# Optimization experiments

Measured on AMD Instinct MI355X. Metric: run time of the kernel, lower is better.

The kernel has to match this reference:

```python
"""One inference step (2 trunk layers) of a hybrid decoder: interleaved GLA (layer 0) / HGRN2 (layer 1) token mixers,
each layer wrapped in a macaron pair of half-step SwiGLU FFNs, followed by a gated per-layer input embedding.
Pre-RMSNorm before every sub-layer, plain residual adds, one final RMSNorm.

Inputs:
  x_prompt   (BATCH, SEQ, D_MODEL)          new sequences, positions 0..SEQ-1, zero initial state
  x_sample   (DEC_BATCH, DEC_SEQ, D_MODEL)  new tokens at positions PAST_LEN..PAST_LEN+DEC_SEQ-1
  state_gla  (N_GLA, DEC_BATCH, GLA_HEADS, GLA_DK, GLA_DV)      GLA recurrent matrix state per GLA layer
  state_hgrn (N_HGRN, DEC_BATCH, HGRN_HEADS, HGRN_DF, HGRN_DI)  HGRN2 expanded state per HGRN2 layer
  p_prompt   (DEPTH, BATCH, SEQ, PLE_DIM), p_sample (DEPTH, DEC_BATCH, DEC_SEQ, PLE_DIM)  per-layer input embeddings
  then all weights.
Returns the tuple
  (y_prompt        (BATCH, SEQ, D_MODEL),
   y_sample        (DEC_BATCH, DEC_SEQ, D_MODEL),
   new_gla_prompt  (N_GLA, BATCH, GLA_HEADS, GLA_DK, GLA_DV),
   new_gla_sample  (N_GLA, DEC_BATCH, GLA_HEADS, GLA_DK, GLA_DV),
   new_hgrn_prompt (N_HGRN, BATCH, HGRN_HEADS, HGRN_DF, HGRN_DI),
   new_hgrn_sample (N_HGRN, DEC_BATCH, HGRN_HEADS, HGRN_DF, HGRN_DI))
"""
import jax, jax.numpy as jnp
from jax import lax
import numpy as np

D_MODEL = 1024
BATCH = 8
SEQ = 2048
DEPTH = 2
DEC_BATCH = 128
DEC_SEQ = 4

N_MIXERS = 2
N_GLA = (DEPTH + 1) // 2
N_HGRN = DEPTH // 2
CHUNK = 64
GLA_HEADS = 4
GLA_KEY_DIM = D_MODEL // 2
GLA_VAL_DIM = D_MODEL
GLA_DK = GLA_KEY_DIM // GLA_HEADS
GLA_DV = GLA_VAL_DIM // GLA_HEADS
GLA_GATE_RANK = 16
GLA_GATE_NORM = 16.0
HGRN_EXPAND = 128
HGRN_HEADS = D_MODEL // HGRN_EXPAND
HGRN_F_DIM = D_MODEL
HGRN_I_DIM = D_MODEL
HGRN_DF = HGRN_F_DIM // HGRN_HEADS
HGRN_DI = HGRN_I_DIM // HGRN_HEADS
D_FF = 2816
PLE_DIM = 256
RMS_EPS = 1e-6


def rms_norm(x, w):
    xf = x.astype(jnp.float32)
    y = xf * lax.rsqrt(jnp.mean(xf * xf, axis=-1, keepdims=True) + RMS_EPS)
    return (y * w.astype(jnp.float32)).astype(x.dtype)


def swiglu(h, w_gu, w_down):
    gate, up = jnp.split(h @ w_gu, 2, axis=-1)
    return (jax.nn.silu(gate) * up) @ w_down


def chunked_gated_linear_recurrence(q, k, v, g, s0, scale):
    '''S_t = diag(exp(g_t)) S_{t-1} + k_t^T v_t ; o_t = scale * q_t S_t  (per-token, inclusive of t).
    q, k, g: (B, T, H, K); v: (B, T, H, V); s0: (B, H, K, V). Chunks of length c are a blocking
    device only: intra-chunk terms use the exact masked pairwise decay, so every token reads
    exactly the state after its own update. Returns o (B, T, H, V) and final state (B, H, K, V).'''
    B, T, H, K = q.shape
    V = v.shape[-1]
    c = min(CHUNK, T)
    n = -(-T // c)
    pad = n * c - T
    f32 = jnp.float32
    q, k, v, g = (a.astype(f32) for a in (q, k, v, g))
    if pad:
        pw = ((0, 0), (0, pad), (0, 0), (0, 0))
        q, k, v, g = (jnp.pad(a, pw) for a in (q, k, v, g))
    to_chunks = lambda a: jnp.moveaxis(a.reshape(B, n, c, H, a.shape[-1]), 1, 0)
    mask = jnp.tril(jnp.ones((c, c), dtype=bool))[None, :, :, None, None]

    def step(S, inp):
        qc, kc, vc, gc = inp
        b = jnp.cumsum(gc, axis=1)
        rel = b[:, :, None] - b[:, None, :]
        decay = jnp.exp(jnp.where(mask, rel, -jnp.inf))
        attn = jnp.einsum('bthk,bshk,btshk->bhts', qc, kc, decay) * scale
        o_intra = jnp.einsum('bhts,bshv->bthv', attn, vc)
        o_inter = jnp.einsum('bthk,bhkv->bthv', qc * jnp.exp(b), S) * scale
        b_last = b[:, -1]
        k_dec = kc * jnp.exp(b_last[:, None] - b)
        S_new = S * jnp.exp(b_last)[..., None] + jnp.einsum('bshk,bshv->bhkv', k_dec, vc)
        return S_new, o_intra + o_inter

    S, o = lax.scan(step, s0.astype(f32), (to_chunks(q), to_chunks(k), to_chunks(v), to_chunks(g)))
    o = jnp.moveaxis(o, 0, 1).reshape(B, n * c, H, V)[:, :T]
    return o, S.astype(s0.dtype)


def gla_mixer(u, w_in, w_gk_up, b_gk, gn, w_out, s0):
    B, T, _ = u.shape
    z = u @ w_in
    cuts = np.cumsum([GLA_KEY_DIM, GLA_KEY_DIM, GLA_VAL_DIM, GLA_VAL_DIM]).tolist()
    q, k, v, g, r = jnp.split(z, cuts, axis=-1)
    gk = jax.nn.log_sigmoid((r @ w_gk_up + b_gk).astype(jnp.float32)) / GLA_GATE_NORM
    heads = lambda a, d: a.reshape(B, T, GLA_HEADS, d)
    o, s = chunked_gated_linear_recurrence(heads(q, GLA_DK), heads(k, GLA_DK), heads(v, GLA_DV),
                                           heads(gk, GLA_DK), s0, GLA_DK ** -0.5)
    o = rms_norm(o.astype(u.dtype), gn) * jax.nn.silu(heads(g, GLA_DV))
    return o.reshape(B, T, GLA_VAL_DIM) @ w_out, s


def hgrn2_mixer(u, w_in, gn, w_out, lb, s0):
    B, T, _ = u.shape
    z = u @ w_in
    cuts = [HGRN_F_DIM, 2 * HGRN_F_DIM, 2 * HGRN_F_DIM + HGRN_I_DIM]
    q, f, i, g = jnp.split(z, cuts, axis=-1)
    q = jax.nn.silu(q)
    f = f.astype(jnp.float32)
    log_f = jnp.logaddexp(jnp.log(lb), jnp.log1p(-lb) + jax.nn.log_sigmoid(f))
    k = (1.0 - lb) * jax.nn.sigmoid(-f)
    heads = lambda a, d: a.reshape(B, T, HGRN_HEADS, d)
    o, s = chunked_gated_linear_recurrence(heads(q, HGRN_DF), heads(k, HGRN_DF), heads(i, HGRN_DI),
                                           heads(log_f, HGRN_DF), s0, 1.0)
    o = rms_norm(o.astype(u.dtype), gn) * jax.nn.silu(heads(g, HGRN_DI))
    return o.reshape(B, T, HGRN_I_DIM) @ w_out, s


def trunk(x, p, st_gla, st_hgrn, ffn1_norm, ffn1_w_gu, ffn1_w_down, mix_norm,
          gla_w_in, gla_w_gk_up, gla_b_gk, gla_gn, gla_w_out,
          hgrn_w_in, hgrn_gn, hgrn_w_out, hgrn_lower_bounds,
          ffn2_norm, ffn2_w_gu, ffn2_w_down, ple_norm, ple_w_gate, ple_w_proj, final_norm):
    lbs = jax.nn.softmax(hgrn_lower_bounds.astype(jnp.float32), axis=0)
    lbs = jnp.cumsum(lbs, axis=0) - lbs[0]
    new_gla, new_hgrn = [], []
    h = x
    for li in range(DEPTH):
        h = h + 0.5 * swiglu(rms_norm(h, ffn1_norm[li]), ffn1_w_gu[li], ffn1_w_down[li])
        u = rms_norm(h, mix_norm[li])
        j = li // N_MIXERS
        if li % N_MIXERS == 0:
            m, s = gla_mixer(u, gla_w_in[j], gla_w_gk_up[j], gla_b_gk[j], gla_gn[j], gla_w_out[j], st_gla[j])
            new_gla.append(s)
        else:
            m, s = hgrn2_mixer(u, hgrn_w_in[j], hgrn_gn[j], hgrn_w_out[j], lbs[li], st_hgrn[j])
            new_hgrn.append(s)
        h = h + m
        h = h + 0.5 * swiglu(rms_norm(h, ffn2_norm[li]), ffn2_w_gu[li], ffn2_w_down[li])
        gate = jax.nn.sigmoid(rms_norm(h, ple_norm[li]) @ ple_w_gate[li])
        h = h + gate * (p[li] @ ple_w_proj[li])
    return rms_norm(h, final_norm), jnp.stack(new_gla), jnp.stack(new_hgrn)


def setup_inputs(seed: int = 0) -> dict:
    key = jax.random.key(seed)
    ks = iter(jax.random.split(key, 40))
    nrm = lambda shape, scale: jax.random.normal(next(ks), shape, jnp.float32) * scale
    gain = lambda shape: 1.0 + nrm(shape, 0.02)
    D = D_MODEL
    gla_in_w = 2 * GLA_KEY_DIM + 2 * GLA_VAL_DIM + GLA_GATE_RANK
    hgrn_in_w = 2 * HGRN_F_DIM + 2 * HGRN_I_DIM
    return {
        'x_prompt': nrm((BATCH, SEQ, D), 1.0),
        'x_sample': nrm((DEC_BATCH, DEC_SEQ, D), 1.0),
        'state_gla': nrm((N_GLA, DEC_BATCH, GLA_HEADS, GLA_DK, GLA_DV), 0.5),
        'state_hgrn': nrm((N_HGRN, DEC_BATCH, HGRN_HEADS, HGRN_DF, HGRN_DI), 0.5),
        'p_prompt': nrm((DEPTH, BATCH, SEQ, PLE_DIM), 1.0),
        'p_sample': nrm((DEPTH, DEC_BATCH, DEC_SEQ, PLE_DIM), 1.0),
        'ffn1_norm': gain((DEPTH, D)),
        'ffn1_w_gu': nrm((DEPTH, D, 2 * D_FF), D ** -0.5),
        'ffn1_w_down': nrm((DEPTH, D_FF, D), D_FF ** -0.5),
        'mix_norm': gain((DEPTH, D)),
        'gla_w_in': nrm((N_GLA, D, gla_in_w), D ** -0.5),
        'gla_w_gk_up': nrm((N_GLA, GLA_GATE_RANK, GLA_KEY_DIM), GLA_GATE_RANK ** -0.5),
        'gla_b_gk': nrm((N_GLA, GLA_KEY_DIM), 0.1),
        'gla_gn': gain((N_GLA, GLA_DV)),
        'gla_w_out': nrm((N_GLA, GLA_VAL_DIM, D), GLA_VAL_DIM ** -0.5),
        'hgrn_w_in': nrm((N_HGRN, D, hgrn_in_w), D ** -0.5),
        'hgrn_gn': gain((N_HGRN, HGRN_DI)),
        'hgrn_w_out': nrm((N_HGRN, HGRN_I_DIM, D), HGRN_I_DIM ** -0.5),
        'hgrn_lower_bounds': nrm((DEPTH, HGRN_F_DIM), 0.1),
        'ffn2_norm': gain((DEPTH, D)),
        'ffn2_w_gu': nrm((DEPTH, D, 2 * D_FF), D ** -0.5),
        'ffn2_w_down': nrm((DEPTH, D_FF, D), D_FF ** -0.5),
        'ple_norm': gain((DEPTH, D)),
        'ple_w_gate': nrm((DEPTH, D, D), D ** -0.5),
        'ple_w_proj': nrm((DEPTH, PLE_DIM, D), PLE_DIM ** -0.5),
        'final_norm': gain((D,)),
    }


def reference(x_prompt, x_sample, state_gla, state_hgrn, p_prompt, p_sample,
              ffn1_norm, ffn1_w_gu, ffn1_w_down, mix_norm,
              gla_w_in, gla_w_gk_up, gla_b_gk, gla_gn, gla_w_out,
              hgrn_w_in, hgrn_gn, hgrn_w_out, hgrn_lower_bounds,
              ffn2_norm, ffn2_w_gu, ffn2_w_down, ple_norm, ple_w_gate, ple_w_proj, final_norm):
    weights = (ffn1_norm, ffn1_w_gu, ffn1_w_down, mix_norm,
               gla_w_in, gla_w_gk_up, gla_b_gk, gla_gn, gla_w_out,
               hgrn_w_in, hgrn_gn, hgrn_w_out, hgrn_lower_bounds,
               ffn2_norm, ffn2_w_gu, ffn2_w_down, ple_norm, ple_w_gate, ple_w_proj, final_norm)
    bp = x_prompt.shape[0]
    zero_gla = jnp.zeros((N_GLA, bp, GLA_HEADS, GLA_DK, GLA_DV), jnp.float32)
    zero_hgrn = jnp.zeros((N_HGRN, bp, HGRN_HEADS, HGRN_DF, HGRN_DI), jnp.float32)
    y_prompt, gla_prompt, hgrn_prompt = trunk(x_prompt, p_prompt, zero_gla, zero_hgrn, *weights)
    y_sample, gla_sample, hgrn_sample = trunk(x_sample, p_sample, state_gla, state_hgrn, *weights)
    return (y_prompt, y_sample, gla_prompt, gla_sample, hgrn_prompt, hgrn_sample)
```

## Files before the change

### kernel.hip

```cpp
#include <hip/hip_runtime.h>
#include <cstdio>
#include <cstdint>
#ifndef MK_N_LAUNCHES
#define MK_N_LAUNCHES 1
#endif
#ifndef PROBE_MODE
#define PROBE_MODE 0
#endif
#ifndef EXTRA_SYNCS
#define EXTRA_SYNCS 0
#endif
namespace pg8 {
#define PG8_LAS __attribute__((address_space(3)))
typedef unsigned short bf16_t;
typedef short bf16x8 __attribute__((ext_vector_type(8)));
typedef float f32x4 __attribute__((ext_vector_type(4)));
typedef unsigned u32x4 __attribute__((ext_vector_type(4)));
constexpr int BM = 256, BK = 64, HALF = 128, HTB = HALF * BK * 2  , STAGE_BYTES = 8 * HTB, NXCD = 8, WGM = 8;

__host__ __device__ __forceinline__ int lds_byte(int r, int c) { const int st = (r >> 4) * 2 + (c >> 5), rr = r & 15, cc = c & 31, ob = rr * 64 + cc * 2; return st * 1024 + (ob ^ (((ob >> 9) & 1) << 5)); }
__host__ __device__ __forceinline__ void stage_rc(int b, int& R, int& C) { const int st = b / 1024, sb = b % 1024, swz = sb ^ (((sb >> 9) & 1) << 5); R = (st >> 1) * 16 + swz / 64; C = (st & 1) * 32 + (swz % 64) / 2; }
__host__ __device__ __forceinline__ int perm32(int rho) { const int n = rho >> 4, i = rho & 15; return 8 * (i >> 2) + 4 * n + (i & 3); }

struct Unit { int pm, pn; };
struct Gemm { const bf16_t* A; const bf16_t* Bt; int M, N, K; };

struct StaticOrder {
    int nM, nN, nwg, G, c;
    __host__ __device__ void init(int M, int N, int G_, int c_) { nM = M / BM; nN = N / BM; nwg = nM * nN; G = G_; c = c_; }
    __host__ __device__ bool next(int i, Unit& u) const {
        const long L = (long)i * G + c; if (L >= nwg) return false;
        int wgid = (int)L; { const int q = nwg / NXCD, r = nwg % NXCD, xcd = wgid % NXCD, off = wgid / NXCD; wgid = (xcd < r ? xcd * (q + 1) : r * (q + 1) + (xcd - r) * q) + off; }
        const int nig = WGM * nN, gid = wgid / nig, fm = gid * WGM, gsz = (nM - fm) < WGM ? (nM - fm) : WGM;
        u.pm = fm + ((wgid % nig) % gsz); u.pn = (wgid % nig) / gsz; return true;
    }
    __device__ __forceinline__ void a_ready(const Unit&) const {}
    __device__ __forceinline__ void done(const Unit&) const {}
};

__device__ __forceinline__ unsigned cvt_pk_bf16(float lo, float hi) { unsigned r; asm volatile("v_cvt_pk_bf16_f32 %0, %1, %2" : "=v"(r) : "v"(lo), "v"(hi)); return r; }
typedef float f32x2 __attribute__((ext_vector_type(2)));
typedef unsigned u32x2 __attribute__((ext_vector_type(2)));
__device__ __forceinline__ float row_scale(const float* rs, int row) {
    const f32x4* p = (const f32x4*)(rs + (size_t)row * 16);
    const f32x4 a = p[0], b = p[1], c = p[2], d = p[3];
    const float s = ((a[0] + a[1]) + (a[2] + a[3])) + ((b[0] + b[1]) + (b[2] + b[3])) + ((c[0] + c[1]) + (c[2] + c[3])) + ((d[0] + d[1]) + (d[2] + d[3]));
    return rsqrtf(s * (1.0f / 1024.0f) + 1e-6f);
}
__device__ __forceinline__ float sigm(float x) { return __builtin_amdgcn_rcpf(1.0f + __expf(-x)); }
struct EpiSwiglu {
    static constexpr bool PERM = true, AFTER_DRAIN = false;
    bf16_t* O; int ldc; const float* rs;
    __device__ __forceinline__ void operator()(const f32x4 (&acc)[2][2][4][2], const Unit& u, int wr, int wc, int fr_, int fq_) const {
        int ln_ = fr_ + 16 * fq_; asm volatile("" : "+v"(ln_)); const int fr = ln_ & 15, fq = ln_ >> 4;
        const int row0 = u.pm * BM + wr * 64 + fr, col0 = u.pn * HALF + wc * 32 + 8 * fq;
#pragma unroll
        for (int ai = 0; ai < 2; ++ai)
#pragma unroll
            for (int m = 0; m < 4; ++m) { const int row = row0 + ai * HALF + m * 16; const float s = row_scale(rs, row);
                float o[8];
#pragma unroll
                for (int n = 0; n < 2; ++n)
#pragma unroll
                    for (int i = 0; i < 4; ++i) { const float g = acc[ai][0][m][n][i] * s, up = acc[ai][1][m][n][i] * s; o[n * 4 + i] = g * sigm(g) * up; }
                u32x4 w; w.x = cvt_pk_bf16(o[0], o[1]); w.y = cvt_pk_bf16(o[2], o[3]); w.z = cvt_pk_bf16(o[4], o[5]); w.w = cvt_pk_bf16(o[6], o[7]);
                *(u32x4*)(O + (size_t)row * ldc + col0) = w; }
    }
};
struct EpiZ {
    static constexpr bool PERM = true, AFTER_DRAIN = false;
    bf16_t* Z; int ldz; const float* rs; float* R; int r_tile;
    __device__ __forceinline__ void operator()(const f32x4 (&acc)[2][2][4][2], const Unit& u, int wr, int wc, int fr_, int fq_) const {
        int ln_ = fr_ + 16 * fq_; asm volatile("" : "+v"(ln_)); const int fr = ln_ & 15, fq = ln_ >> 4;
        const int row0 = u.pm * BM + wr * 64 + fr, col0 = u.pn * BM + wc * 32 + 8 * fq;
        if (u.pn == r_tile) {
            if (wc == 0 && fq < 2) {
#pragma unroll
                for (int ai = 0; ai < 2; ++ai)
#pragma unroll
                    for (int m = 0; m < 4; ++m) { const int row = row0 + ai * HALF + m * 16; const float s = row_scale(rs, row);
#pragma unroll
                        for (int n = 0; n < 2; ++n) *(f32x4*)(R + (size_t)row * 16 + 8 * fq + 4 * n) = acc[ai][0][m][n] * s; }
            }
            return;
        }
#pragma unroll
        for (int ai = 0; ai < 2; ++ai)
#pragma unroll
            for (int m = 0; m < 4; ++m) { const int row = row0 + ai * HALF + m * 16; const float s = row_scale(rs, row);
#pragma unroll
                for (int bj = 0; bj < 2; ++bj) { const f32x4 v0 = acc[ai][bj][m][0] * s, v1 = acc[ai][bj][m][1] * s;
                    u32x4 w; w.x = cvt_pk_bf16(v0[0], v0[1]); w.y = cvt_pk_bf16(v0[2], v0[3]); w.z = cvt_pk_bf16(v1[0], v1[1]); w.w = cvt_pk_bf16(v1[2], v1[3]);
                    *(u32x4*)(Z + (size_t)row * ldz + col0 + bj * HALF) = w; } }
    }
};
struct EpiResid {
    static constexpr bool PERM = false, AFTER_DRAIN = false;
    float* h; bf16_t* hb; float* rs_out; float alpha;
    __device__ __forceinline__ void operator()(const f32x4 (&acc)[2][2][4][2], const Unit& u, int wr, int wc, int fr_, int fq_) const {
        int ln_ = fr_ + 16 * fq_; asm volatile("" : "+v"(ln_)); const int fr = ln_ & 15, fq = ln_ >> 4;
        const int row0 = u.pm * BM + wr * 64 + fr, col0 = u.pn * BM + wc * 32 + 4 * fq;
#pragma unroll
        for (int ai = 0; ai < 2; ++ai)
#pragma unroll
            for (int m = 0; m < 4; ++m) { const int row = row0 + ai * HALF + m * 16; float ss = 0.f;
#pragma unroll
                for (int bj = 0; bj < 2; ++bj)
#pragma unroll
                    for (int n = 0; n < 2; ++n) { const size_t off = (size_t)row * 1024 + col0 + bj * HALF + n * 16;
                        const f32x4 o = *(const f32x4*)(h + off) + acc[ai][bj][m][n] * alpha; *(f32x4*)(h + off) = o;
                        ss += (o[0] * o[0] + o[1] * o[1]) + (o[2] * o[2] + o[3] * o[3]);
                        u32x2 w; w.x = cvt_pk_bf16(o[0], o[1]); w.y = cvt_pk_bf16(o[2], o[3]); *(u32x2*)(hb + off) = w; }
                ss += __shfl_xor(ss, 16); ss += __shfl_xor(ss, 32);
                if (fq == 0) rs_out[(size_t)row * 16 + u.pn * 4 + wc] = ss; }
    }
};
struct EpiStoreF32 {
    static constexpr bool PERM = false, AFTER_DRAIN = false;
    float* O;
    __device__ __forceinline__ void operator()(const f32x4 (&acc)[2][2][4][2], const Unit& u, int wr, int wc, int fr_, int fq_) const {
        int ln_ = fr_ + 16 * fq_; asm volatile("" : "+v"(ln_)); const int fr = ln_ & 15, fq = ln_ >> 4;
        const int row0 = u.pm * BM + wr * 64 + fr, col0 = u.pn * BM + wc * 32 + 4 * fq;
#pragma unroll
        for (int ai = 0; ai < 2; ++ai)
#pragma unroll
            for (int m = 0; m < 4; ++m)
#pragma unroll
                for (int bj = 0; bj < 2; ++bj)
#pragma unroll
                    for (int n = 0; n < 2; ++n) *(f32x4*)(O + (size_t)(row0 + ai * HALF + m * 16) * 1024 + col0 + bj * HALF + n * 16) = acc[ai][bj][m][n];
    }
};
struct EpiPle {
    static constexpr bool PERM = false, AFTER_DRAIN = false;
    float* h; bf16_t* hb; const float* rs_in; float* rs_out; const float* pp;
    __device__ __forceinline__ void operator()(const f32x4 (&acc)[2][2][4][2], const Unit& u, int wr, int wc, int fr_, int fq_) const {
        int ln_ = fr_ + 16 * fq_; asm volatile("" : "+v"(ln_)); const int fr = ln_ & 15, fq = ln_ >> 4;
        const int row0 = u.pm * BM + wr * 64 + fr, col0 = u.pn * BM + wc * 32 + 4 * fq;
#pragma unroll
        for (int ai = 0; ai < 2; ++ai)
#pragma unroll
            for (int m = 0; m < 4; ++m) { const int row = row0 + ai * HALF + m * 16; const float s = row_scale(rs_in, row); float ss = 0.f;
#pragma unroll
                for (int bj = 0; bj < 2; ++bj)
#pragma unroll
                    for (int n = 0; n < 2; ++n) { const size_t off = (size_t)row * 1024 + col0 + bj * HALF + n * 16;
                        const f32x4 a = acc[ai][bj][m][n] * s, p = *(const f32x4*)(pp + off); f32x4 o = *(const f32x4*)(h + off);
                        o[0] += sigm(a[0]) * p[0]; o[1] += sigm(a[1]) * p[1]; o[2] += sigm(a[2]) * p[2]; o[3] += sigm(a[3]) * p[3];
                        *(f32x4*)(h + off) = o; ss += (o[0] * o[0] + o[1] * o[1]) + (o[2] * o[2] + o[3] * o[3]);
                        u32x2 w; w.x = cvt_pk_bf16(o[0], o[1]); w.y = cvt_pk_bf16(o[2], o[3]); *(u32x2*)(hb + off) = w; }
                ss += __shfl_xor(ss, 16); ss += __shfl_xor(ss, 32);
                if (fq == 0) rs_out[(size_t)row * 16 + u.pn * 4 + wc] = ss; }
    }
};
template <class Epi, class Sched, bool ALIGN_EPI = false, bool SP2 = false>
__device__ __forceinline__ void gemm_phase(PG8_LAS unsigned char* lds, const Gemm g, const Sched& S, const Epi& E, const int tid) {
    const int wid = __builtin_amdgcn_readfirstlane(tid >> 6), lane = tid & 63, wr = wid >> 2, wc = wid & 3, fr = lane & 15, fq = lane >> 4;
    const int K = g.K, nt = K / BK;
    unsigned voffA[2], voffB[2];
#pragma unroll
    for (int i = 0; i < 2; ++i) { int R, C; stage_rc(tid * 16 + i * 8192, R, C); const int Rb = Epi::PERM ? ((R & ~31) + perm32(R & 31)) : R;
        voffA[i] = (unsigned)(R * K + C) * 2u; voffB[i] = (unsigned)(Rb * K + C) * 2u; }
    const size_t kstep = (size_t)(BK * 2);
    const size_t hstep = (size_t)HALF * K * 2;
    const size_t tstep = 2 * hstep;
    const unsigned ldsw = (unsigned)wid * 1024u;
    const int aoff = lds_byte(wr * 64 + fr, fq * 8), boff = lds_byte(wc * 32 + fr, fq * 8);
#define PG8_SA(b, h) (((b) * 2 + (h)) * HTB)
#define PG8_SB(b, h) ((4 + (b) * 2 + (h)) * HTB)
#define PG8_STAGE(bufoff, gbase, voff) do { _Pragma("unroll") for (int _i = 0; _i < 2; ++_i) \
        __builtin_amdgcn_global_load_lds((const unsigned*)((const char*)(gbase) + (voff)[_i]), (PG8_LAS unsigned*)(lds + (bufoff) + ldsw + _i * 8192), 16, 0, 0); } while (0)
#define PG8_LDA(dst, b, h) do { _Pragma("unroll") for (int m = 0; m < 4; ++m) _Pragma("unroll") for (int k = 0; k < 2; ++k) dst[m][k] = *(const PG8_LAS bf16x8*)(lds + PG8_SA(b, h) + aoff + m * 2048 + k * 1024); } while (0)
#define PG8_LDB(dst, b, h) do { _Pragma("unroll") for (int n = 0; n < 2; ++n) _Pragma("unroll") for (int k = 0; k < 2; ++k) dst[n][k] = *(const PG8_LAS bf16x8*)(lds + PG8_SB(b, h) + boff + n * 2048 + k * 1024); } while (0)
#define PG8_MMA(ai, bj, At, Bt) do { __builtin_amdgcn_s_setprio(1); _Pragma("unroll") for (int m = 0; m < 4; ++m) _Pragma("unroll") for (int n = 0; n < 2; ++n) _Pragma("unroll") for (int k = 0; k < 2; ++k) \
        acc[ai][bj][m][n] = __builtin_amdgcn_mfma_f32_16x16x32_bf16(Bt[n][k], At[m][k], acc[ai][bj][m][n], 0, 0, 0); __builtin_amdgcn_s_setprio(0); } while (0)
#define PG8_WAIT_V(n) asm volatile("s_waitcnt vmcnt(" #n ")" ::: "memory")
#define PG8_WAIT_L(n) asm volatile("s_waitcnt lgkmcnt(" #n ")" ::: "memory")
#define PG8_BAR __builtin_amdgcn_s_barrier()
#define PG8_SCHED __builtin_amdgcn_sched_barrier(0)
    Unit cur, nxt; int ui = 0;
    if (!S.next(0, cur)) return;
    f32x4 acc[2][2][4][2];
#pragma unroll
    for (int a = 0; a < 2; ++a)
#pragma unroll
        for (int b = 0; b < 2; ++b)
#pragma unroll
            for (int m = 0; m < 4; ++m)
#pragma unroll
                for (int n = 0; n < 2; ++n) acc[a][b][m][n] = (f32x4){0.f, 0.f, 0.f, 0.f};
    bf16x8 At[4][2], B0[2][2], B1[2][2];
    const char* cA = (const char*)g.A + (size_t)cur.pm * tstep; const char* cB = (const char*)g.Bt + (size_t)cur.pn * tstep;
    S.a_ready(cur);
    if constexpr (SP2) {
        PG8_STAGE(PG8_SB(0, 0), cB, voffB); PG8_STAGE(PG8_SB(0, 1), cB + hstep, voffB); PG8_STAGE(PG8_SA(0, 0), cA, voffA); PG8_STAGE(PG8_SA(0, 1), cA + hstep, voffA);
        if (wr == 1) PG8_BAR;
        PG8_WAIT_V(2); PG8_BAR;
        PG8_STAGE(PG8_SB(1, 0), cB + kstep, voffB); PG8_STAGE(PG8_SA(1, 0), cA + kstep, voffA); PG8_STAGE(PG8_SB(1, 1), cB + hstep + kstep, voffB);
        PG8_WAIT_V(6); PG8_BAR;
    } else {
        PG8_STAGE(PG8_SB(0, 0), cB, voffB); PG8_STAGE(PG8_SA(0, 0), cA, voffA); PG8_STAGE(PG8_SB(0, 1), cB + hstep, voffB); PG8_STAGE(PG8_SA(0, 1), cA + hstep, voffA);
        if (wr == 1) PG8_BAR;
        PG8_WAIT_V(4); PG8_BAR;
        PG8_STAGE(PG8_SB(1, 0), cB + kstep, voffB); PG8_STAGE(PG8_SA(1, 0), cA + kstep, voffA); PG8_STAGE(PG8_SB(1, 1), cB + hstep + kstep, voffB);
        PG8_WAIT_V(6); PG8_BAR;
    }
    for (;;) {
        const bool has_next = S.next(ui + 1, nxt);
        const char* nA = has_next ? (const char*)g.A + (size_t)nxt.pm * tstep : cA; const char* nB = has_next ? (const char*)g.Bt + (size_t)nxt.pn * tstep : cB;
        for (int t = 0; t < nt; t += 2) {
            const bool last = (t == nt - 2);
            const char* a1 = cA + (size_t)(t + 1) * kstep;
            const char* a2 = last ? nA : cA + (size_t)(t + 2) * kstep; const char* b2 = last ? nB : cB + (size_t)(t + 2) * kstep;
            const char* a3 = a2 + kstep; const char* b3 = b2 + kstep;
            if (last && has_next) S.a_ready(nxt);
            if constexpr (SP2) {
            PG8_LDB(B0, 0, 0); PG8_LDB(B1, 0, 1); PG8_SCHED; PG8_LDA(At, 0, 0); PG8_STAGE(PG8_SA(1, 1), a1 + hstep, voffA);
            PG8_WAIT_V(8); PG8_WAIT_L(0); PG8_BAR; PG8_MMA(0, 0, At, B0); PG8_MMA(0, 1, At, B1); PG8_BAR; PG8_SCHED;
            PG8_LDA(At, 0, 1); PG8_STAGE(PG8_SB(0, 0), b2, voffB); PG8_STAGE(PG8_SB(0, 1), b2 + hstep, voffB); PG8_STAGE(PG8_SA(0, 0), a2, voffA);
            PG8_WAIT_V(8); PG8_WAIT_L(0); PG8_BAR; PG8_MMA(1, 0, At, B0); PG8_MMA(1, 1, At, B1); PG8_BAR; PG8_SCHED;
            PG8_LDB(B0, 1, 0); PG8_LDB(B1, 1, 1); PG8_SCHED; PG8_LDA(At, 1, 0); PG8_STAGE(PG8_SA(0, 1), a2 + hstep, voffA);
            PG8_WAIT_V(8); PG8_WAIT_L(0); PG8_BAR; PG8_MMA(0, 0, At, B0); PG8_MMA(0, 1, At, B1); PG8_BAR; PG8_SCHED;
            PG8_LDA(At, 1, 1); PG8_STAGE(PG8_SB(1, 0), b3, voffB); PG8_STAGE(PG8_SB(1, 1), b3 + hstep, voffB); PG8_STAGE(PG8_SA(1, 0), a3, voffA);
            PG8_WAIT_V(8); PG8_WAIT_L(0); PG8_BAR; PG8_MMA(1, 0, At, B0); PG8_MMA(1, 1, At, B1); PG8_BAR; PG8_SCHED;
            } else {
            PG8_LDB(B0, 0, 0); PG8_SCHED; PG8_LDA(At, 0, 0); PG8_STAGE(PG8_SA(1, 1), a1 + hstep, voffA);
            PG8_WAIT_L(8); PG8_BAR; PG8_WAIT_L(0); PG8_MMA(0, 0, At, B0); PG8_BAR; PG8_SCHED;
            PG8_LDB(B1, 0, 1); PG8_STAGE(PG8_SB(0, 0), b2, voffB);
            PG8_BAR; PG8_WAIT_L(0); PG8_MMA(0, 1, At, B1); PG8_BAR;
            PG8_LDA(At, 0, 1); PG8_STAGE(PG8_SA(0, 0), a2, voffA);
            PG8_BAR; PG8_WAIT_L(0); PG8_MMA(1, 0, At, B0); PG8_BAR; PG8_SCHED;
            PG8_STAGE(PG8_SB(0, 1), b2 + hstep, voffB);
            PG8_WAIT_V(6); PG8_BAR; PG8_MMA(1, 1, At, B1); PG8_BAR;
            PG8_LDB(B0, 1, 0); PG8_SCHED; PG8_LDA(At, 1, 0); PG8_STAGE(PG8_SA(0, 1), a2 + hstep, voffA);
            PG8_WAIT_L(8); PG8_BAR; PG8_WAIT_L(0); PG8_MMA(0, 0, At, B0); PG8_BAR; PG8_SCHED;
            PG8_LDB(B1, 1, 1); PG8_STAGE(PG8_SB(1, 0), b3, voffB);
            PG8_BAR; PG8_WAIT_L(0); PG8_MMA(0, 1, At, B1); PG8_BAR;
            PG8_LDA(At, 1, 1); PG8_STAGE(PG8_SA(1, 0), a3, voffA);
            PG8_BAR; PG8_WAIT_L(0); PG8_MMA(1, 0, At, B0); PG8_BAR; PG8_SCHED;
            PG8_STAGE(PG8_SB(1, 1), b3 + hstep, voffB);
            PG8_WAIT_V(6); PG8_BAR; PG8_MMA(1, 1, At, B1); PG8_BAR;
            }
        }
        if constexpr (ALIGN_EPI) { if (wr == 0) PG8_BAR; }
        if constexpr (!Epi::AFTER_DRAIN) { E(acc, cur, wr, wc, fr, fq); S.done(cur); }
        if (!has_next) break;
#pragma unroll
        for (int a = 0; a < 2; ++a)
#pragma unroll
            for (int b = 0; b < 2; ++b)
#pragma unroll
                for (int m = 0; m < 4; ++m)
#pragma unroll
                    for (int n = 0; n < 2; ++n) acc[a][b][m][n] = (f32x4){0.f, 0.f, 0.f, 0.f};
        cur = nxt; cA = nA; cB = nB; ++ui;
        if constexpr (ALIGN_EPI) { if (wr == 1) PG8_BAR; }
    }
    PG8_WAIT_V(0);
    if constexpr (!ALIGN_EPI) { if (wr == 0) PG8_BAR; }
    PG8_BAR;
    if constexpr (Epi::AFTER_DRAIN) { E.fused(acc, cur, wr, wc, fr, fq, lds, wid, lane); S.done(cur); }
#undef PG8_SA
#undef PG8_SB
#undef PG8_STAGE
#undef PG8_LDA
#undef PG8_LDB
#undef PG8_MMA
#undef PG8_WAIT_V
#undef PG8_WAIT_L
#undef PG8_BAR
#undef PG8_SCHED
}
}
#include <hip/hip_cooperative_groups.h>
namespace cg = cooperative_groups;
#define LAS __attribute__((address_space(3)))
typedef unsigned short bf16;
typedef float f32x4 __attribute__((ext_vector_type(4)));
typedef short bf16x8 __attribute__((ext_vector_type(8)));
typedef unsigned v4u __attribute__((ext_vector_type(4)));
typedef unsigned v2u __attribute__((ext_vector_type(2)));
constexpr int D = 1024, NPR = 16384, NSM = 512, M = NPR + NSM, SEQ = 2048, NB = 8, DB = 128, FF = 2816, PLE = 256, NCH = 32;
constexpr int NWAVES = 8, LDS_BYTES = 147456, NPH = 22;
constexpr size_t WGU_SZ = (size_t)5632 * 1024 * 2, WDN_SZ = (size_t)1024 * 2816 * 2, WSQ_SZ = (size_t)1024 * 1024 * 2, WPP_SZ = (size_t)1024 * 256 * 2;
constexpr size_t OFF_WGU = 0, OFF_WDN = OFF_WGU + 4 * WGU_SZ, OFF_WGIN = OFF_WDN + 4 * WDN_SZ, OFF_WHIN = OFF_WGIN + (size_t)3328 * 1024 * 2,
    OFF_WOUT = OFF_WHIN + (size_t)4096 * 1024 * 2, OFF_WPG = OFF_WOUT + 2 * WSQ_SZ, OFF_WPP = OFF_WPG + 2 * WSQ_SZ, OFF_HB = OFF_WPP + 2 * WPP_SZ;
constexpr size_t HB_SZ = (size_t)M * 1024 * 2;
constexpr size_t OFF_BIG = OFF_HB + 2 * HB_SZ, OFF_PB = OFF_BIG + (size_t)M * 4096 * 2, PB_SZ = (size_t)M * 256 * 2, OFF_AB = OFF_PB + 2 * PB_SZ,
    OFF_DB = OFF_AB + (size_t)2048 * 4096 * 2, OFF_RS = OFF_DB + (size_t)2048 * 128 * 4, RS_SZ = (size_t)M * 16 * 4, OFF_R = OFF_RS + 2 * RS_SZ, WS_END = OFF_R + RS_SZ, OFF_CTL = WS_END, CTL_BYTES = 16384, WS_TOTAL = OFF_CTL + CTL_BYTES;
constexpr size_t OUT_YS = (size_t)NPR * D, OUT_GP = (size_t)M * D, OUT_GS = OUT_GP + 1048576, OUT_HP = OUT_GS + 16777216, OUT_HS = OUT_HP + 1048576, OUT_END = OUT_HS + 16777216;

__device__ __forceinline__ float bf2f(unsigned short u) { return __uint_as_float((unsigned)u << 16); }
__device__ __forceinline__ float bflo(unsigned u) { return __uint_as_float(u << 16); }
__device__ __forceinline__ float bfhi(unsigned u) { return __uint_as_float(u & 0xffff0000u); }
__device__ __forceinline__ unsigned pk2(float lo, float hi) { return pg8::cvt_pk_bf16(lo, hi); }
__device__ __forceinline__ float sigm(float x) { return __builtin_amdgcn_rcpf(1.0f + __expf(-x)); }
__device__ __forceinline__ float logsig(float x) { return fminf(x, 0.f) - __logf(1.0f + __expf(-fabsf(x))); }
__device__ __forceinline__ float wave_sum(float v) {
#pragma unroll
    for (int o = 1; o < 64; o <<= 1) v += __shfl_xor(v, o);
    return v;
}
#define LDS_WAIT() asm volatile("s_waitcnt lgkmcnt(0)" ::: "memory")

__device__ __forceinline__ void tr_item(const float* W, int Nsrc, int K, bf16* WT, const float* sk, int item, int nblk, int mode, int nvalid, LAS float* scr, int lane) {
    const int kb = item / nblk, nb = item % nblk, k0 = 64 * kb, n0 = 32 * nb;
    int src0 = n0, valid = 32;
    if (mode == 1) { const int pn = n0 >> 8, within = n0 & 255, half = within >> 7, j = within & 127; src0 = half * FF + 128 * pn + j; }
    if (mode == 2) { valid = nvalid - n0; valid = valid < 0 ? 0 : (valid > 32 ? 32 : valid); }
    const int c = lane & 31;
#pragma unroll
    for (int i = 0; i < 32; ++i) { const int kk = 2 * i + (lane >> 5); float v = 0.f; if (c < valid) v = W[(size_t)(k0 + kk) * Nsrc + src0 + c]; if (sk) v *= sk[k0 + kk]; scr[kk * 33 + c] = v; }
    LDS_WAIT();
    const int ch = lane & 7;
#pragma unroll
    for (int j = 0; j < 4; ++j) { const int n = (lane >> 3) + 8 * j; const LAS float* s = scr + (8 * ch) * 33 + n;
        v4u o; o.x = pk2(s[0 * 33], s[1 * 33]); o.y = pk2(s[2 * 33], s[3 * 33]); o.z = pk2(s[4 * 33], s[5 * 33]); o.w = pk2(s[6 * 33], s[7 * 33]);
        *(v4u*)(WT + (size_t)(n0 + n) * K + k0 + 8 * ch) = o; }
    LDS_WAIT();
}
struct Args { const float* in[26]; float* out; unsigned char* ws; int ph_lo, ph_hi; };
typedef const Args __attribute__((address_space(4))) CArgs;

__device__ __forceinline__ void prologue(CArgs* a, unsigned char* ws, float* outp, LAS unsigned char* lds, int tid, int bid, int G) {
    const int lane = tid & 63, wave = tid >> 6;
    LAS float* scr = (LAS float*)(lds + wave * 16384);
    const int gw = bid * NWAVES + wave, NGW = G * NWAVES;
    constexpr int I_GU = 16 * 176, I_DN = 44 * 32, I_GIN = 16 * 104, I_HIN = 16 * 128, I_SQ = 16 * 32, I_PP = 4 * 32;
    constexpr int NITEMS = 4 * I_GU + 4 * I_DN + I_GIN + I_HIN + 4 * I_SQ + 2 * I_PP;
    for (int it = gw; it < NITEMS; it += NGW) {
        int r = it;
        if (r < 4 * I_GU) { const int q = r / I_GU, li = q >> 1, f = q & 1; r -= q * I_GU;
            tr_item((f ? a->in[20] : a->in[7]) + (size_t)li * 1024 * 5632, 5632, 1024, (bf16*)(ws + OFF_WGU + q * WGU_SZ), (f ? a->in[19] : a->in[6]) + li * 1024, r, 176, 1, 0, scr, lane); continue; }
        r -= 4 * I_GU;
        if (r < 4 * I_DN) { const int q = r / I_DN, li = q >> 1, f = q & 1; r -= q * I_DN;
            tr_item((f ? a->in[21] : a->in[8]) + (size_t)li * 2816 * 1024, 1024, 2816, (bf16*)(ws + OFF_WDN + q * WDN_SZ), nullptr, r, 32, 0, 0, scr, lane); continue; }
        r -= 4 * I_DN;
        if (r < I_GIN) { tr_item(a->in[10], 3088, 1024, (bf16*)(ws + OFF_WGIN), a->in[9], r, 104, 2, 3088, scr, lane); continue; }
        r -= I_GIN;
        if (r < I_HIN) { tr_item(a->in[15], 4096, 1024, (bf16*)(ws + OFF_WHIN), a->in[9] + 1024, r, 128, 0, 0, scr, lane); continue; }
        r -= I_HIN;
        if (r < I_SQ) { tr_item(a->in[14], 1024, 1024, (bf16*)(ws + OFF_WOUT), nullptr, r, 32, 0, 0, scr, lane); continue; }
        r -= I_SQ;
        if (r < I_SQ) { tr_item(a->in[17], 1024, 1024, (bf16*)(ws + OFF_WOUT + WSQ_SZ), nullptr, r, 32, 0, 0, scr, lane); continue; }
        r -= I_SQ;
        if (r < 2 * I_SQ) { const int li = r / I_SQ; r -= li * I_SQ;
            tr_item(a->in[23] + (size_t)li * 1024 * 1024, 1024, 1024, (bf16*)(ws + OFF_WPG + li * WSQ_SZ), a->in[22] + li * 1024, r, 32, 0, 0, scr, lane); continue; }
        r -= 2 * I_SQ;
        { const int li = r / I_PP; r -= li * I_PP;
            tr_item(a->in[24] + (size_t)li * 256 * 1024, 1024, 256, (bf16*)(ws + OFF_WPP + li * WPP_SZ), nullptr, r, 32, 0, 0, scr, lane); }
    }
    bf16* hb = (bf16*)(ws + OFF_HB); float* rs = (float*)(ws + OFF_RS);
    for (int m = gw; m < M; m += NGW) {
        const float* xr = m < NPR ? a->in[0] + (size_t)m * D : a->in[1] + (size_t)(m - NPR) * D;
        float ss = 0.f;
#pragma unroll
        for (int j = 0; j < 4; ++j) { const f32x4 v = *((const f32x4*)xr + lane + 64 * j); ss += (v[0] * v[0] + v[1] * v[1]) + (v[2] * v[2] + v[3] * v[3]);
            *((f32x4*)(outp + (size_t)m * D) + lane + 64 * j) = v; v2u w; w.x = pk2(v[0], v[1]); w.y = pk2(v[2], v[3]); *((v2u*)(hb + (size_t)m * D) + lane + 64 * j) = w; }
        ss = wave_sum(ss);
        if (lane < 16) rs[(size_t)m * 16 + lane] = lane == 0 ? ss : 0.f;
    }
    const int gt = bid * (NWAVES * 64) + tid, NGT = G * NWAVES * 64;
    for (int e = gt; e < 2 * M * 32; e += NGT) { const int li = e / (M * 32), rem = e % (M * 32), m = rem >> 5, c8 = (rem & 31) * 8;
        const float* src = m < NPR ? a->in[4] + ((size_t)li * NPR + m) * 256 + c8 : a->in[5] + ((size_t)li * NSM + (m - NPR)) * 256 + c8;
        const f32x4 v0 = *(const f32x4*)src, v1 = *(const f32x4*)(src + 4);
        v4u w; w.x = pk2(v0[0], v0[1]); w.y = pk2(v0[2], v0[3]); w.z = pk2(v1[0], v1[1]); w.w = pk2(v1[2], v1[3]);
        *(v4u*)((bf16*)(ws + OFF_PB + li * PB_SZ) + (size_t)m * 256 + c8) = w; }
}
template <bool HG> struct MX {
    static constexpr int H = HG ? 8 : 4, DV = HG ? 128 : 256, LDZ = HG ? 4096 : 3328, KC = HG ? 1024 : 512, VC = HG ? 2048 : 1024, GC = HG ? 3072 : 2048, VR = DV / 64, NVG = DV / 16, NVR = DV / 64;
    static constexpr float scale = HG ? 1.0f : 0.08838834764831845f;
};
template <bool HG> __device__ __forceinline__ void prep_phase(LAS unsigned char* lds, bf16* Z, const float* R, const float* wup, const float* bgk, const float* lowb, bf16* AB, float* DBUF, int tid, int bid, int G) {
    typedef MX<HG> C; constexpr int H = C::H, DV = C::DV, LDZ = C::LDZ, KC = C::KC, VC = C::VC, VR = C::VR, VP = DV + 8, QP = 136;
    LAS float* gl = (LAS float*)lds; LAS float* segs = (LAS float*)(lds + 32768);
    LAS bf16* qe_s = (LAS bf16*)(lds + 34816); LAS bf16* kn_s = (LAS bf16*)(lds + 52224); LAS bf16* kd_s = (LAS bf16*)(lds + 69632); LAS bf16* v_s = (LAS bf16*)(lds + 87040);
    const int t = tid >> 3, cs = tid & 7, j0 = cs * 16, lane = tid & 63, w = tid >> 6;
    for (int unit = bid; unit < NB * H * NCH; unit += G) {
        const int n = unit % NCH, bh = unit / NCH, h = bh % H, b = bh / H;
        const size_t tok0 = (size_t)b * SEQ + 64 * n, m = tok0 + t;
        __syncthreads();
        float lbc[16];
        {
            float g[16];
            if constexpr (!HG) {
                f32x4 r4[4];
#pragma unroll
                for (int i = 0; i < 4; ++i) r4[i] = *(const f32x4*)(R + m * 16 + 4 * i);
#pragma unroll
                for (int q = 0; q < 4; ++q) { const f32x4 bv = *(const f32x4*)(bgk + h * 128 + j0 + 4 * q); g[4 * q] = bv[0]; g[4 * q + 1] = bv[1]; g[4 * q + 2] = bv[2]; g[4 * q + 3] = bv[3]; }
#pragma unroll
                for (int i = 0; i < 16; ++i) { const float ri = r4[i >> 2][i & 3]; const float* wp = wup + i * 512 + h * 128 + j0;
#pragma unroll
                    for (int q = 0; q < 4; ++q) { const f32x4 wv = *(const f32x4*)(wp + 4 * q); g[4 * q] += ri * wv[0]; g[4 * q + 1] += ri * wv[1]; g[4 * q + 2] += ri * wv[2]; g[4 * q + 3] += ri * wv[3]; } }
#pragma unroll
                for (int jj = 0; jj < 16; ++jj) { g[jj] = logsig(g[jj]) * (1.0f / 16.0f); lbc[jj] = 0.f; }
            } else {
                const v4u f0 = *(const v4u*)(Z + m * LDZ + KC + h * 128 + j0), f1 = *(const v4u*)(Z + m * LDZ + KC + h * 128 + j0 + 8);
                const unsigned fw[8] = {f0.x, f0.y, f0.z, f0.w, f1.x, f1.y, f1.z, f1.w};
#pragma unroll
                for (int jj = 0; jj < 16; ++jj) { const float f = (jj & 1) ? bfhi(fw[jj >> 1]) : bflo(fw[jj >> 1]);
                    const float x0 = lowb[h * 128 + j0 + jj], x1 = lowb[1024 + h * 128 + j0 + jj];
                    const float a = logsig(x1 - x0), b2 = logsig(x0 - x1) + logsig(f), mx = fmaxf(a, b2);
                    g[jj] = mx + __logf(1.0f + __expf(-fabsf(a - b2))); lbc[jj] = sigm(x0 - x1); }
            }
#pragma unroll
            for (int q = 0; q < 4; ++q) *(LAS f32x4*)(gl + t * 128 + j0 + 4 * q) = (f32x4){g[4 * q], g[4 * q + 1], g[4 * q + 2], g[4 * q + 3]};
        }
        __syncthreads();
        {
            const int j = tid & 127, sg = tid >> 7; float acc = 0.f;
#pragma unroll
            for (int i = 0; i < 16; ++i) { acc += gl[(16 * sg + i) * 128 + j]; gl[(16 * sg + i) * 128 + j] = acc; }
            segs[sg * 128 + j] = acc;
            __syncthreads();
            float off = 0.f;
            for (int s2 = 0; s2 < sg; ++s2) off += segs[s2 * 128 + j];
            if (sg) {
#pragma unroll
                for (int i = 0; i < 16; ++i) gl[(16 * sg + i) * 128 + j] += off; }
        }
        __syncthreads();
        {
            bf16* qp = Z + m * LDZ + h * 128 + j0; const bf16* kp = Z + m * LDZ + KC + h * 128 + j0;
            const v4u q0 = *(const v4u*)qp, q1 = *(const v4u*)(qp + 8), k0 = *(const v4u*)kp, k1 = *(const v4u*)(kp + 8);
            const unsigned qw[8] = {q0.x, q0.y, q0.z, q0.w, q1.x, q1.y, q1.z, q1.w}, kw[8] = {k0.x, k0.y, k0.z, k0.w, k1.x, k1.y, k1.z, k1.w};
            float bb[16], bl[16];
#pragma unroll
            for (int q = 0; q < 4; ++q) { const f32x4 x = *(const LAS f32x4*)(gl + t * 128 + j0 + 4 * q), y = *(const LAS f32x4*)(gl + 63 * 128 + j0 + 4 * q);
                bb[4 * q] = x[0]; bb[4 * q + 1] = x[1]; bb[4 * q + 2] = x[2]; bb[4 * q + 3] = x[3]; bl[4 * q] = y[0]; bl[4 * q + 1] = y[1]; bl[4 * q + 2] = y[2]; bl[4 * q + 3] = y[3]; }
            float qe[16], kn[16], kd[16];
#pragma unroll
            for (int jj = 0; jj < 16; ++jj) { float qv = (jj & 1) ? bfhi(qw[jj >> 1]) : bflo(qw[jj >> 1]); float kv = (jj & 1) ? bfhi(kw[jj >> 1]) : bflo(kw[jj >> 1]);
                if constexpr (HG) { qv = qv * sigm(qv); kv = lbc[jj] * sigm(-kv); }
                qe[jj] = qv * __expf(bb[jj]) * C::scale; kn[jj] = kv * __expf(-bb[jj]); kd[jj] = kv * __expf(bl[jj] - bb[jj]); }
            v4u o0, o1;
            o0.x = pk2(qe[0], qe[1]); o0.y = pk2(qe[2], qe[3]); o0.z = pk2(qe[4], qe[5]); o0.w = pk2(qe[6], qe[7]); o1.x = pk2(qe[8], qe[9]); o1.y = pk2(qe[10], qe[11]); o1.z = pk2(qe[12], qe[13]); o1.w = pk2(qe[14], qe[15]);
            *(v4u*)qp = o0; *(v4u*)(qp + 8) = o1; *(LAS v4u*)(qe_s + t * QP + j0) = o0; *(LAS v4u*)(qe_s + t * QP + j0 + 8) = o1;
            o0.x = pk2(kn[0], kn[1]); o0.y = pk2(kn[2], kn[3]); o0.z = pk2(kn[4], kn[5]); o0.w = pk2(kn[6], kn[7]); o1.x = pk2(kn[8], kn[9]); o1.y = pk2(kn[10], kn[11]); o1.z = pk2(kn[12], kn[13]); o1.w = pk2(kn[14], kn[15]);
            *(LAS v4u*)(kn_s + t * QP + j0) = o0; *(LAS v4u*)(kn_s + t * QP + j0 + 8) = o1;
            o0.x = pk2(kd[0], kd[1]); o0.y = pk2(kd[2], kd[3]); o0.z = pk2(kd[4], kd[5]); o0.w = pk2(kd[6], kd[7]); o1.x = pk2(kd[8], kd[9]); o1.y = pk2(kd[10], kd[11]); o1.z = pk2(kd[12], kd[13]); o1.w = pk2(kd[14], kd[15]);
            *(LAS v4u*)(kd_s + t * QP + j0) = o0; *(LAS v4u*)(kd_s + t * QP + j0 + 8) = o1;
            if (t == 63) {
#pragma unroll
                for (int q = 0; q < 4; ++q) *(f32x4*)(DBUF + (size_t)unit * 128 + j0 + 4 * q) = (f32x4){__expf(bl[4 * q]), __expf(bl[4 * q + 1]), __expf(bl[4 * q + 2]), __expf(bl[4 * q + 3])}; }
            const bf16* vp = Z + m * LDZ + VC + h * DV + cs * (DV / 8);
#pragma unroll
            for (int q = 0; q < DV / 64; ++q) *(LAS v4u*)(v_s + t * VP + cs * (DV / 8) + 8 * q) = *(const v4u*)(vp + 8 * q);
        }
        __syncthreads();
        {
            const int r = lane & 15, quad = lane >> 4, tb = w >> 1;
#pragma unroll
            for (int e = 0; e < 2; ++e) { const int sb = 2 * (w & 1) + e; f32x4 c = {0.f, 0.f, 0.f, 0.f};
                if (sb <= tb) {
#pragma unroll
                    for (int ks = 0; ks < 4; ++ks) { const bf16x8 av = *(const LAS bf16x8*)(kn_s + (16 * sb + r) * QP + 32 * ks + 8 * quad), bv = *(const LAS bf16x8*)(qe_s + (16 * tb + r) * QP + 32 * ks + 8 * quad);
                        c = __builtin_amdgcn_mfma_f32_16x16x32_bf16(av, bv, c, 0, 0, 0); } }
                const int tc = 16 * tb + r, s0 = 16 * sb + 4 * quad;
                v2u o; o.x = pk2(s0 <= tc ? c[0] : 0.f, s0 + 1 <= tc ? c[1] : 0.f); o.y = pk2(s0 + 2 <= tc ? c[2] : 0.f, s0 + 3 <= tc ? c[3] : 0.f);
                *(v2u*)(AB + (size_t)unit * 4096 + tc * 64 + s0) = o; }
        }
        {
            const int j = tid >> 2, sq = tid & 3; unsigned pw[8];
#pragma unroll
            for (int i = 0; i < 8; ++i) pw[i] = (unsigned)kd_s[(16 * sq + 2 * i) * QP + j] | ((unsigned)kd_s[(16 * sq + 2 * i + 1) * QP + j] << 16);
            bf16* dst = Z + (tok0 + (j >> 1)) * LDZ + KC + h * 128 + (j & 1) * 64 + 16 * sq;
            *(v4u*)dst = (v4u){pw[0], pw[1], pw[2], pw[3]}; *(v4u*)(dst + 8) = (v4u){pw[4], pw[5], pw[6], pw[7]};
        }
        for (int c = tid; c < DV * 4; c += NWAVES * 64) { const int v = c >> 2, sq = c & 3; unsigned pw[8];
#pragma unroll
            for (int i = 0; i < 8; ++i) pw[i] = (unsigned)v_s[(16 * sq + 2 * i) * VP + v] | ((unsigned)v_s[(16 * sq + 2 * i + 1) * VP + v] << 16);
            bf16* dst = Z + (tok0 + v / VR) * LDZ + VC + h * DV + (v % VR) * 64 + 16 * sq;
            *(v4u*)dst = (v4u){pw[0], pw[1], pw[2], pw[3]}; *(v4u*)(dst + 8) = (v4u){pw[4], pw[5], pw[6], pw[7]}; }
    }
}
template <bool HG> __device__ __forceinline__ void scan_stream(const bf16* Z, const bf16* AB, const float* DBUF, bf16* O, float* Sout, int sid, int lane) {
    typedef MX<HG> C; constexpr int H = C::H, DV = C::DV, LDZ = C::LDZ, KC = C::KC, VC = C::VC, VR = C::VR, NVG = C::NVG;
    const int vg = sid % NVG, bh = sid / NVG, h = bh % H, b = bh / H, r = lane & 15, quad = lane >> 4;
    f32x4 S[8];
#pragma unroll
    for (int i = 0; i < 8; ++i) S[i] = (f32x4){0.f, 0.f, 0.f, 0.f};
    const int v = 16 * vg + r;
    for (int n = 0; n < NCH; ++n) {
        const int unit = bh * NCH + n; const size_t tok0 = (size_t)b * SEQ + 64 * n;
        const bf16* vtp = Z + (tok0 + v / VR) * LDZ + VC + h * DV + (v % VR) * 64 + 8 * quad;
        const bf16x8 vb0 = *(const bf16x8*)vtp, vb1 = *(const bf16x8*)(vtp + 32);
        v2u qlo[4][4], qhi[4][4]; bf16x8 af[4][2], kf[8][2]; f32x4 dv[8];
#pragma unroll
        for (int tb = 0; tb < 4; ++tb) { const bf16* qp = Z + (tok0 + 16 * tb + r) * LDZ + h * 128 + 4 * quad;
#pragma unroll
            for (int ks = 0; ks < 4; ++ks) { qlo[tb][ks] = *(const v2u*)(qp + 32 * ks); qhi[tb][ks] = *(const v2u*)(qp + 32 * ks + 16); }
            const bf16* ap = AB + (size_t)unit * 4096 + (16 * tb + r) * 64 + 8 * quad;
            af[tb][0] = *(const bf16x8*)ap; af[tb][1] = *(const bf16x8*)(ap + 32); }
        __builtin_amdgcn_sched_barrier(0);
        bf16x8 sb[4];
#pragma unroll
        for (int ks = 0; ks < 4; ++ks) { v4u p; p.x = pk2(S[2 * ks][0], S[2 * ks][1]); p.y = pk2(S[2 * ks][2], S[2 * ks][3]); p.z = pk2(S[2 * ks + 1][0], S[2 * ks + 1][1]); p.w = pk2(S[2 * ks + 1][2], S[2 * ks + 1][3]);
            sb[ks] = __builtin_bit_cast(bf16x8, p); }
        f32x4 o[4];
#pragma unroll
        for (int tb = 0; tb < 4; ++tb) { o[tb] = (f32x4){0.f, 0.f, 0.f, 0.f};
#pragma unroll
            for (int ks = 0; ks < 4; ++ks)
                o[tb] = __builtin_amdgcn_mfma_f32_16x16x32_bf16(__builtin_bit_cast(bf16x8, ((v4u){qlo[tb][ks].x, qlo[tb][ks].y, qhi[tb][ks].x, qhi[tb][ks].y})), sb[ks], o[tb], 0, 0, 0);
            o[tb] = __builtin_amdgcn_mfma_f32_16x16x32_bf16(af[tb][0], vb0, o[tb], 0, 0, 0);
            o[tb] = __builtin_amdgcn_mfma_f32_16x16x32_bf16(af[tb][1], vb1, o[tb], 0, 0, 0); }
        __builtin_amdgcn_sched_barrier(0);
#pragma unroll
        for (int kb = 0; kb < 8; ++kb) { const int k = 16 * kb + r; const bf16* kp = Z + (tok0 + (k >> 1)) * LDZ + KC + h * 128 + (k & 1) * 64 + 8 * quad;
            kf[kb][0] = *(const bf16x8*)kp; kf[kb][1] = *(const bf16x8*)(kp + 32); }
#pragma unroll
        for (int kb = 0; kb < 8; ++kb) dv[kb] = *(const f32x4*)(DBUF + (size_t)unit * 128 + 16 * kb + 4 * quad);
        __builtin_amdgcn_sched_barrier(0);
#pragma unroll
        for (int tb = 0; tb < 4; ++tb) { bf16* op = O + (tok0 + 16 * tb + 4 * quad) * 1024 + h * DV + 16 * vg + r;
            const unsigned p01 = pk2(o[tb][0], o[tb][1]), p23 = pk2(o[tb][2], o[tb][3]);
            op[0] = (bf16)(p01 & 0xffffu); op[1024] = (bf16)(p01 >> 16); op[2048] = (bf16)(p23 & 0xffffu); op[3072] = (bf16)(p23 >> 16); }
#pragma unroll
        for (int kb = 0; kb < 8; ++kb) { S[kb] = S[kb] * dv[kb];
            S[kb] = __builtin_amdgcn_mfma_f32_16x16x32_bf16(kf[kb][0], vb0, S[kb], 0, 0, 0);
            S[kb] = __builtin_amdgcn_mfma_f32_16x16x32_bf16(kf[kb][1], vb1, S[kb], 0, 0, 0); }
    }
#pragma unroll
    for (int kb = 0; kb < 8; ++kb)
#pragma unroll
        for (int j = 0; j < 4; ++j) Sout[((size_t)bh * 128 + 16 * kb + 4 * quad + j) * DV + v] = S[kb][j];
}
template <bool HG> __device__ __forceinline__ void sample_unit(LAS float* wl, const bf16* Z, const float* R, const float* wup, const float* bgk, const float* lowb, const float* S0, float* Sout, bf16* O, int u, int lane) {
    typedef MX<HG> C; constexpr int H = C::H, DV = C::DV, LDZ = C::LDZ, KC = C::KC, VC = C::VC, NVR = C::NVR;
    const int vr = u % NVR, bh = u / NVR, h = bh % H, b = bh / H; const size_t m0 = (size_t)NPR + 4 * b;
    float pa[10];
#pragma unroll
    for (int i = 0; i < 10; ++i) pa[i] = 0.f;
#pragma unroll
    for (int kk = 0; kk < 2; ++kk) { const int k = lane + 64 * kk, hk = h * 128 + k; float g[4], q[4], kv[4];
#pragma unroll
        for (int t = 0; t < 4; ++t) { const bf16* zr = Z + (m0 + t) * LDZ; q[t] = bf2f(zr[hk]); const float kz = bf2f(zr[KC + hk]);
            if constexpr (!HG) { float x = bgk[hk];
#pragma unroll
                for (int i = 0; i < 16; ++i) x += R[(m0 + t) * 16 + i] * wup[i * 512 + hk];
                g[t] = logsig(x) * (1.0f / 16.0f); kv[t] = kz;
            } else { const float x0 = lowb[hk], x1 = lowb[1024 + hk]; const float a = logsig(x1 - x0), b2 = logsig(x0 - x1) + logsig(kz), mx = fmaxf(a, b2);
                g[t] = mx + __logf(1.0f + __expf(-fabsf(a - b2))); kv[t] = sigm(x0 - x1) * sigm(-kz); q[t] = q[t] * sigm(q[t]); } }
        float bb[4]; bb[0] = g[0]; bb[1] = bb[0] + g[1]; bb[2] = bb[1] + g[2]; bb[3] = bb[2] + g[3];
        float qe[4], kn[4];
#pragma unroll
        for (int t = 0; t < 4; ++t) { qe[t] = q[t] * __expf(bb[t]) * C::scale; kn[t] = kv[t] * __expf(-bb[t]); wl[k * 12 + t] = qe[t]; wl[k * 12 + 4 + t] = kv[t] * __expf(bb[3] - bb[t]); }
        wl[k * 12 + 8] = __expf(bb[3]);
        int idx = 0;
#pragma unroll
        for (int t = 0; t < 4; ++t)
#pragma unroll
            for (int s = 0; s <= t; ++s) pa[idx++] += qe[t] * kn[s];
    }
#pragma unroll
    for (int i = 0; i < 10; ++i) pa[i] = wave_sum(pa[i]);
    float vv[4], o[4];
#pragma unroll
    for (int s = 0; s < 4; ++s) vv[s] = bf2f(Z[(m0 + s) * LDZ + VC + h * DV + 64 * vr + lane]);
    { int idx = 0;
#pragma unroll
        for (int t = 0; t < 4; ++t) { o[t] = 0.f;
#pragma unroll
            for (int s = 0; s <= t; ++s) o[t] += pa[idx++] * vv[s]; } }
    LDS_WAIT();
    const float* sp = S0 + ((size_t)bh * 128) * DV + 64 * vr + lane; float* dp = Sout + ((size_t)bh * 128) * DV + 64 * vr + lane;
#pragma unroll 8
    for (int k = 0; k < 128; ++k) { const float s0 = sp[(size_t)k * DV]; const f32x4 q4 = *(const LAS f32x4*)(wl + k * 12), k4 = *(const LAS f32x4*)(wl + k * 12 + 4); const float d = wl[k * 12 + 8];
        o[0] += q4[0] * s0; o[1] += q4[1] * s0; o[2] += q4[2] * s0; o[3] += q4[3] * s0;
        dp[(size_t)k * DV] = d * s0 + ((k4[0] * vv[0] + k4[1] * vv[1]) + (k4[2] * vv[2] + k4[3] * vv[3])); }
#pragma unroll
    for (int t = 0; t < 4; ++t) O[(m0 + t) * 1024 + h * DV + 64 * vr + lane] = (bf16)(pk2(o[t], 0.f) & 0xffffu);
    LDS_WAIT();
}
template <bool HG> __device__ __forceinline__ void gate_phase(const bf16* Z, bf16* O, const float* gn, int gw, int ngw, int lane) {
    typedef MX<HG> C; constexpr int H = C::H, DV = C::DV, LDZ = C::LDZ, GC = C::GC, E = DV / 64;
    for (int task = gw; task < M * H; task += ngw) { const int m = task / H, h = task % H;
        bf16* op = O + (size_t)m * 1024 + h * DV + E * lane; const bf16* gp = Z + (size_t)m * LDZ + GC + h * DV + E * lane;
        float x[E], g[E];
        if constexpr (E == 4) { const v2u xo = *(const v2u*)op, go = *(const v2u*)gp; x[0] = bflo(xo.x); x[1] = bfhi(xo.x); x[2] = bflo(xo.y); x[3] = bfhi(xo.y); g[0] = bflo(go.x); g[1] = bfhi(go.x); g[2] = bflo(go.y); g[3] = bfhi(go.y); }
        else { const unsigned xo = *(const unsigned*)op, go = *(const unsigned*)gp; x[0] = bflo(xo); x[1] = bfhi(xo); g[0] = bflo(go); g[1] = bfhi(go); }
        float ss = 0.f;
#pragma unroll
        for (int e = 0; e < E; ++e) ss += x[e] * x[e];
        ss = wave_sum(ss); const float rinv = rsqrtf(ss * (1.0f / DV) + 1e-6f);
        float y[E];
#pragma unroll
        for (int e = 0; e < E; ++e) y[e] = x[e] * rinv * gn[E * lane + e] * (g[e] * sigm(g[e]));
        if constexpr (E == 4) { v2u w; w.x = pk2(y[0], y[1]); w.y = pk2(y[2], y[3]); *(v2u*)op = w; } else { *(unsigned*)op = pk2(y[0], y[1]); }
    }
}
template <int NKS> __device__ __forceinline__ void mini_acc(f32x4 (&acc)[2][4], const bf16* ap, size_t lda, const bf16* bp, size_t ldb) {
#pragma unroll
    for (int c = 0; c < NKS; c += 4) {
        bf16x8 af[4][2], bfr[4][4];
#pragma unroll
        for (int ks = 0; ks < 4; ++ks) if (c + ks < NKS) {
#pragma unroll
            for (int rb = 0; rb < 2; ++rb) af[ks][rb] = *(const bf16x8*)(ap + (size_t)(16 * rb) * lda + 32 * (c + ks));
#pragma unroll
            for (int cb = 0; cb < 4; ++cb) bfr[ks][cb] = *(const bf16x8*)(bp + (size_t)(16 * cb) * ldb + 32 * (c + ks)); }
        __builtin_amdgcn_sched_barrier(0);
#pragma unroll
        for (int ks = 0; ks < 4; ++ks) if (c + ks < NKS) {
#pragma unroll
            for (int rb = 0; rb < 2; ++rb)
#pragma unroll
                for (int cb = 0; cb < 4; ++cb) acc[rb][cb] = __builtin_amdgcn_mfma_f32_16x16x32_bf16(bfr[ks][cb], af[ks][rb], acc[rb][cb], 0, 0, 0); }
        __builtin_amdgcn_sched_barrier(0);
    }
}
template <int MODE, int K> __device__ __forceinline__ void mini_gemm(LAS unsigned char* lds, const bf16* A, const bf16* Bt, const bf16* A2, const bf16* Bt2, float* h, bf16* hb_out, const float* rs_in, float* rs_out, float alpha, int tid, int bid, int G) {
    const int lane = tid & 63, w = tid >> 6, r = lane & 15, quad = lane >> 4;
    LAS float* P = (LAS float*)lds; LAS float* P2 = (LAS float*)(lds + 65536);
    for (int mt = bid; mt < 256; mt += G) {
        const int rt = mt >> 4, ct = mt & 15, row0 = NPR + 32 * rt, col0 = 64 * ct;
        f32x4 acc[2][4];
#pragma unroll
        for (int rb = 0; rb < 2; ++rb)
#pragma unroll
            for (int cb = 0; cb < 4; ++cb) acc[rb][cb] = (f32x4){0.f, 0.f, 0.f, 0.f};
        constexpr int KW = K / 8;
        mini_acc<KW / 32>(acc, A + (size_t)(row0 + r) * K + w * KW + 8 * quad, K, Bt + (size_t)(col0 + r) * K + w * KW + 8 * quad, K);
#pragma unroll
        for (int rb = 0; rb < 2; ++rb)
#pragma unroll
            for (int cb = 0; cb < 4; ++cb) *(LAS f32x4*)(P + (w * 32 + 16 * rb + r) * 64 + 16 * cb + 4 * quad) = acc[rb][cb];
        if constexpr (MODE == 1) {
#pragma unroll
            for (int rb = 0; rb < 2; ++rb)
#pragma unroll
                for (int cb = 0; cb < 4; ++cb) acc[rb][cb] = (f32x4){0.f, 0.f, 0.f, 0.f};
            mini_acc<1>(acc, A2 + (size_t)(row0 + r) * 256 + w * 32 + 8 * quad, 256, Bt2 + (size_t)(col0 + r) * 256 + w * 32 + 8 * quad, 256);
#pragma unroll
            for (int rb = 0; rb < 2; ++rb)
#pragma unroll
                for (int cb = 0; cb < 4; ++cb) *(LAS f32x4*)(P2 + (w * 32 + 16 * rb + r) * 64 + 16 * cb + 4 * quad) = acc[rb][cb];
        }
        __syncthreads();
        const int row = tid >> 4, c4 = (tid & 15) * 4; f32x4 v = {0.f, 0.f, 0.f, 0.f}, v2 = {0.f, 0.f, 0.f, 0.f};
#pragma unroll
        for (int ww = 0; ww < 8; ++ww) { v += *(const LAS f32x4*)(P + (ww * 32 + row) * 64 + c4); if constexpr (MODE == 1) v2 += *(const LAS f32x4*)(P2 + (ww * 32 + row) * 64 + c4); }
        const int grow = row0 + row; const size_t off = (size_t)grow * 1024 + col0 + c4;
        f32x4 o = *(const f32x4*)(h + off);
        if constexpr (MODE == 0) o += v * alpha;
        else { const float s = pg8::row_scale(rs_in, grow); o[0] += sigm(v[0] * s) * v2[0]; o[1] += sigm(v[1] * s) * v2[1]; o[2] += sigm(v[2] * s) * v2[2]; o[3] += sigm(v[3] * s) * v2[3]; }
        *(f32x4*)(h + off) = o; v2u pw; pw.x = pk2(o[0], o[1]); pw.y = pk2(o[2], o[3]); *(v2u*)(hb_out + off) = pw;
        float ss = (o[0] * o[0] + o[1] * o[1]) + (o[2] * o[2] + o[3] * o[3]);
        ss += __shfl_xor(ss, 1); ss += __shfl_xor(ss, 2); ss += __shfl_xor(ss, 4); ss += __shfl_xor(ss, 8);
        if ((tid & 15) == 0) rs_out[(size_t)grow * 16 + ct] = ss;
        __syncthreads();
    }
}
#define XB_TMO      128
#define XB_XCNT(j)  (256  + 64 * (j))
#define XB_XSUB(j)  (1280 + 64 * (j))
#define XB_XGEN(j)  (2304 + 64 * (j))
#define XB_TOP      3328
#define XB_TOPGEN   3392
#define XCD_BAR_WORDS 3456
#define XB_SPIN_CAP (1u << 18)

__device__ __forceinline__ unsigned xb_ld(unsigned* p)              { return __hip_atomic_load(p, __ATOMIC_RELAXED, __HIP_MEMORY_SCOPE_AGENT); }
__device__ __forceinline__ unsigned xb_add(unsigned* p, unsigned v) { return __hip_atomic_fetch_add(p, v, __ATOMIC_RELAXED, __HIP_MEMORY_SCOPE_AGENT); }
__device__ __forceinline__ unsigned xb_xcc_id() { return (unsigned)__builtin_amdgcn_s_getreg((3 << 11) | 20) & 0xFu; }
#define XB_SPIN(cond, bar) do { unsigned _sp = 0; while (cond) { __builtin_amdgcn_s_sleep(1); \
    if ((++_sp & 255u) == 0u) { if (xb_ld(&(bar)[XB_TMO])) break; if (_sp > XB_SPIN_CAP) { atomicAdd(&(bar)[XB_TMO], 1u); break; } } } } while (0)

struct XcdBarrier {
    unsigned* bar; unsigned x;
    volatile LAS unsigned* st;
};

__device__ __forceinline__ XcdBarrier xcd_barrier_post(unsigned* bar, volatile LAS unsigned* st) {
    XcdBarrier b; b.bar = bar; b.x = xb_xcc_id(); b.st = st;
    if (threadIdx.x == 0) (void)xb_add(&bar[XB_XCNT(b.x)], 1u);
    return b;
}
__device__ __forceinline__ void xcd_barrier_complete(unsigned* bar, unsigned x, unsigned& nloc, unsigned& nx) {
    const unsigned G = gridDim.x * gridDim.y * gridDim.z;
    unsigned sum, cnt, mine, sp = 0u;
    for (;;) {
        sum = 0u; cnt = 0u; mine = 0u;
#pragma unroll
        for (unsigned j = 0; j < 16; ++j) { const unsigned c = xb_ld(&bar[XB_XCNT(j)]); sum += c; cnt += (c > 0u) ? 1u : 0u; mine = (j == x) ? c : mine; }
        if (sum == G) break;
        __builtin_amdgcn_s_sleep(1);
        if ((++sp & 255u) == 0u) { if (xb_ld(&bar[XB_TMO])) break; if (sp > XB_SPIN_CAP) { atomicAdd(&bar[XB_TMO], 1u); break; } }
    }
    nloc = mine > 0u ? mine : 1u; nx = cnt > 0u ? cnt : 1u;
}

__device__ __forceinline__ void xcd_barrier(const XcdBarrier& b) {
    asm volatile("s_waitcnt vmcnt(0)" ::: "memory");
    __syncthreads();
    if (threadIdx.x == 0) {
        unsigned* bar = b.bar;
        __builtin_amdgcn_s_waitcnt(0);
        unsigned nloc = b.st[0], nx = b.st[1];
        if (nloc == 0u) { xcd_barrier_complete(bar, b.x, nloc, nx); b.st[0] = nloc; b.st[1] = nx; }
        const unsigned old = xb_add(&bar[XB_XSUB(b.x)], 1u);
        const unsigned gen = old / nloc;
        if (old + 1u == (gen + 1u) * nloc) {
            __builtin_amdgcn_fence(__ATOMIC_RELEASE, "agent");
            asm volatile("s_waitcnt vmcnt(0)" ::: "memory");
            const unsigned og = xb_add(&bar[XB_TOP], 1u);
            const unsigned tg = og / nx;
            if (og + 1u == (tg + 1u) * nx) xb_add(&bar[XB_TOPGEN], 1u);
            else XB_SPIN(xb_ld(&bar[XB_TOPGEN]) == tg, bar);
            __builtin_amdgcn_fence(__ATOMIC_ACQUIRE, "agent");
            xb_add(&bar[XB_XGEN(b.x)], 1u);
            asm volatile("s_waitcnt vmcnt(0)" ::: "memory");
        } else {
            XB_SPIN(xb_ld(&bar[XB_XGEN(b.x)]) == gen, bar);
            __builtin_amdgcn_fence(__ATOMIC_ACQUIRE, "agent");
            asm volatile("s_waitcnt vmcnt(0)" ::: "memory");
        }
    }
    __syncthreads();
}

#define MK_TID() int wave = wave_s; asm volatile("" : "+s"(wave)); unsigned ones_ = ~0u; asm volatile("" : "+s"(ones_)); \
    const int lane = (int)__builtin_amdgcn_mbcnt_hi(ones_, __builtin_amdgcn_mbcnt_lo(ones_, 0u)); const int tid = wave * 64 + lane; const int gw = bid * NWAVES + wave, NGW = G * NWAVES; (void)gw; (void)NGW; (void)tid; (void)lane
__global__ void __launch_bounds__(NWAVES * 64, 2) fwd_kernel(Args a) {
    extern __shared__ __attribute__((aligned(16))) unsigned char lds_raw[];
    LAS unsigned char* lds = (LAS unsigned char*)lds_raw;
    cg::grid_group grid = cg::this_grid();
    const int wave_s = __builtin_amdgcn_readfirstlane((int)threadIdx.x >> 6);
    volatile LAS unsigned* bst = (volatile LAS unsigned*)(lds + 131072 + 256);
    if (threadIdx.x < 2) bst[threadIdx.x] = 0u;
    __syncthreads();
    const XcdBarrier xbar = xcd_barrier_post((unsigned*)(a.ws + OFF_CTL), bst);
    const int ph_lo = a.ph_lo, ph_hi = a.ph_hi;
    for (int ph_ = ph_lo; ph_ < ph_hi; ++ph_) {
#if PROBE_MODE
      const int kk_ = (ph_ - 1) % 10; const bool mid_ = ph_ > 0 && ph_ < NPH - 1;
      const int nrep = (PROBE_MODE == 1 && ph_ == 0) || (PROBE_MODE == 2 && mid_ && (kk_ == 0 || kk_ == 7)) || (PROBE_MODE == 3 && mid_ && kk_ == 2) || (PROBE_MODE == 4 && mid_ && kk_ == 4) ? 2 : 1;
      for (int rep = 0; rep < nrep; ++rep) {
#else
      {
#endif
        int ph = ph_; asm volatile("" : "+s"(ph));
        CArgs* ap = (CArgs*)__builtin_amdgcn_kernarg_segment_ptr(); asm volatile("" : "+s"(ap));
        int bid = blockIdx.x; asm volatile("" : "+s"(bid));
        int G = gridDim.x; asm volatile("" : "+s"(G));
        unsigned char* ws = ap->ws; float* hbuf = ap->out;
        if (ph == 0) { MK_TID(); prologue(ap, ws, hbuf, lds, tid, bid, G); }
        else if (ph == NPH - 1) {
            MK_TID(); const float* fw = ap->in[25];
            for (int m = gw; m < M; m += NGW) { f32x4* hr = (f32x4*)(hbuf + (size_t)m * D); f32x4 v[4]; float ss = 0.f;
#pragma unroll
                for (int j = 0; j < 4; ++j) { v[j] = hr[lane + 64 * j]; ss += (v[j][0] * v[j][0] + v[j][1] * v[j][1]) + (v[j][2] * v[j][2] + v[j][3] * v[j][3]); }
                ss = wave_sum(ss); const float rinv = rsqrtf(ss * (1.0f / D) + 1e-6f);
#pragma unroll
                for (int j = 0; j < 4; ++j) { const f32x4 wv = *((const f32x4*)fw + lane + 64 * j); hr[lane + 64 * j] = v[j] * rinv * wv; } }
        } else {
            const int li = (ph - 1) / 10, k = (ph - 1) % 10, cur = li;
            bf16* hb = (bf16*)(ws + OFF_HB + cur * HB_SZ); bf16* ob = (bf16*)(ws + OFF_HB + (cur ^ 1) * HB_SZ);
            float* rs0 = (float*)(ws + OFF_RS); float* rs1 = (float*)(ws + OFF_RS + RS_SZ); float* Rb = (float*)(ws + OFF_R);
            bf16* big = (bf16*)(ws + OFF_BIG);
            if (k == 0 || k == 7) { MK_TID();
                const int f = k == 7; pg8::Gemm g{hb, (const bf16*)(ws + OFF_WGU + (li * 2 + f) * WGU_SZ), M, 2 * FF, D};
                pg8::StaticOrder S; S.init(M, 2 * FF, G, bid); pg8::EpiSwiglu E{big, FF, rs0};
                pg8::gemm_phase<pg8::EpiSwiglu, pg8::StaticOrder, true, true>(lds, g, S, E, tid);
            } else if (k == 1 || k == 8 || k == 6) { MK_TID();
                pg8::Gemm g; float alpha; float* rso;
                if (k == 6) { g = pg8::Gemm{ob, (const bf16*)(ws + OFF_WOUT + li * WSQ_SZ), M, D, D}; alpha = 1.0f; rso = rs0; }
                else { const int f = k == 8; g = pg8::Gemm{big, (const bf16*)(ws + OFF_WDN + (li * 2 + f) * WDN_SZ), M, D, FF}; alpha = 0.5f; rso = rs1; }
                g.M = NPR; pg8::StaticOrder S; S.init(NPR, D, G, bid); pg8::EpiResid E{hbuf, hb, rso, alpha};
                pg8::gemm_phase<pg8::EpiResid, pg8::StaticOrder, true, true>(lds, g, S, E, tid);
                int tid2 = tid; asm volatile("" : "+v"(tid2));
                if (k == 6) mini_gemm<0, D>(lds, g.A, g.Bt, nullptr, nullptr, hbuf, hb, nullptr, rso, alpha, tid2, bid, G);
                else mini_gemm<0, FF>(lds, g.A, g.Bt, nullptr, nullptr, hbuf, hb, nullptr, rso, alpha, tid2, bid, G);
            } else if (k == 2) { MK_TID();
                const int N = li ? 4096 : 3328; pg8::Gemm g{hb, (const bf16*)(ws + (li ? OFF_WHIN : OFF_WGIN)), M, N, D};
                pg8::StaticOrder S; S.init(M, N, G, bid); pg8::EpiZ E{big, N, rs1, Rb, li ? -1 : 12};
                pg8::gemm_phase<pg8::EpiZ, pg8::StaticOrder, true, true>(lds, g, S, E, tid);
            } else if (k == 3) { MK_TID();
                if (li == 0) prep_phase<false>(lds, big, Rb, ap->in[11], ap->in[12], ap->in[18], (bf16*)(ws + OFF_AB), (float*)(ws + OFF_DB), tid, bid, G);
                else prep_phase<true>(lds, big, Rb, ap->in[11], ap->in[12], ap->in[18], (bf16*)(ws + OFF_AB), (float*)(ws + OFF_DB), tid, bid, G);
            } else if (k == 4) { MK_TID();
                if (wave < 2) {
                    for (int sid = bid * 2 + wave; sid < 512; sid += G * 2) {
                        if (li == 0) scan_stream<false>(big, (const bf16*)(ws + OFF_AB), (const float*)(ws + OFF_DB), ob, hbuf + OUT_GP, sid, lane);
                        else scan_stream<true>(big, (const bf16*)(ws + OFF_AB), (const float*)(ws + OFF_DB), ob, hbuf + OUT_HP, sid, lane);
                    }
                } else {
                    LAS float* wl = (LAS float*)(lds + wave * 8192);
                    for (int u = bid * 6 + (wave - 2); u < 2048; u += G * 6) {
                        if (li == 0) sample_unit<false>(wl, big, Rb, ap->in[11], ap->in[12], ap->in[18], ap->in[2], hbuf + OUT_GS, ob, u, lane);
                        else sample_unit<true>(wl, big, Rb, ap->in[11], ap->in[12], ap->in[18], ap->in[3], hbuf + OUT_HS, ob, u, lane);
                    }
                }
            } else if (k == 5) { MK_TID();
                if (li == 0) gate_phase<false>(big, ob, ap->in[13], gw, NGW, lane); else gate_phase<true>(big, ob, ap->in[16], gw, NGW, lane);
            } else { MK_TID();
                float* pp = (float*)(ws + OFF_BIG);
                { pg8::Gemm g{(const bf16*)(ws + OFF_PB + li * PB_SZ), (const bf16*)(ws + OFF_WPP + li * WPP_SZ), NPR, D, PLE};
                  pg8::StaticOrder S; S.init(NPR, D, G, bid); pg8::EpiStoreF32 E{pp};
                  pg8::gemm_phase<pg8::EpiStoreF32, pg8::StaticOrder, true, true>(lds, g, S, E, tid); }
                { int tid2 = tid; asm volatile("" : "+v"(tid2));
                  pg8::Gemm g{hb, (const bf16*)(ws + OFF_WPG + li * WSQ_SZ), NPR, D, D};
                  pg8::StaticOrder S; S.init(NPR, D, G, bid); pg8::EpiPle E{hbuf, ob, rs1, rs0, pp};
                  pg8::gemm_phase<pg8::EpiPle, pg8::StaticOrder, true, true>(lds, g, S, E, tid2); }
                { int tid3 = tid; asm volatile("" : "+v"(tid3));
                  mini_gemm<1, D>(lds, hb, (const bf16*)(ws + OFF_WPG + li * WSQ_SZ), (const bf16*)(ws + OFF_PB + li * PB_SZ), (const bf16*)(ws + OFF_WPP + li * WPP_SZ), hbuf, ob, rs1, rs0, 0.f, tid3, bid, G); }
            }
        }
#if PROBE_MODE
        if (ph_ + 1 < ph_hi || rep + 1 < nrep) grid.sync();
#else
        if (ph_ + 1 < ph_hi) {
            if (ph_ == 0) grid.sync(); else xcd_barrier(xbar);
#if EXTRA_SYNCS
            for (int es = 0; es < EXTRA_SYNCS; ++es) xcd_barrier(xbar);
#endif
        }
#endif
      }
    }
}

extern "C" void kernel_launch(void* const* d_in, const int* in_sizes, int n_in, void* d_out, int out_size, void* d_ws, size_t ws_size, hipStream_t stream) {
    static int grid = 0;
    if (grid == 0) {
        if (n_in != 26 || (size_t)out_size != OUT_END || ws_size < WS_TOTAL) { fprintf(stderr, "kernel_launch: unexpected shapes (n_in %d out %d ws %zu need %zu); nothing launched\n", n_in, out_size, ws_size, (size_t)WS_TOTAL); grid = -1; return; }
        int dev = 0, cus = 0, per_cu = 0;
        if (hipGetDevice(&dev) != hipSuccess || hipDeviceGetAttribute(&cus, hipDeviceAttributeMultiprocessorCount, dev) != hipSuccess) { grid = -1; return; }
        if (hipFuncSetAttribute((const void*)fwd_kernel, hipFuncAttributeMaxDynamicSharedMemorySize, LDS_BYTES) != hipSuccess) { fprintf(stderr, "kernel_launch: hipFuncSetAttribute failed\n"); grid = -1; return; }
        if (hipOccupancyMaxActiveBlocksPerMultiprocessor(&per_cu, (const void*)fwd_kernel, NWAVES * 64, LDS_BYTES) != hipSuccess || per_cu < 1) per_cu = 1;
        (void)hipGetLastError();
        grid = cus * per_cu;
    }
    if (grid < 0) return;
    if (hipMemsetAsync((char*)d_ws + OFF_CTL, 0, CTL_BYTES, stream) != hipSuccess) { fprintf(stderr, "kernel_launch: memset of the barrier words failed\n"); return; }
    Args a{};
    for (int i = 0; i < 26; ++i) a.in[i] = (const float*)d_in[i];
    a.out = (float*)d_out; a.ws = (unsigned char*)d_ws;
#if MK_N_LAUNCHES == 1
    a.ph_lo = 0; a.ph_hi = NPH;
    void* args[] = {&a};
    hipError_t e = hipLaunchCooperativeKernel((const void*)fwd_kernel, dim3(grid), dim3(NWAVES * 64), args, LDS_BYTES, stream);
    if (e != hipSuccess) fprintf(stderr, "kernel_launch: cooperative launch failed: %s (grid %d)\n", hipGetErrorString(e), grid);
#else
    for (int ph = 0; ph < NPH; ++ph) { a.ph_lo = ph; a.ph_hi = ph + 1; hipLaunchKernelGGL(fwd_kernel, dim3(grid), dim3(NWAVES * 64), LDS_BYTES, stream, a); }
#endif
}
```

Measured before the change: 2.822 ms.

## Restructure chunk scan per (batch,head) block and fuse gated output norm into scan

```diff
diff --git a/kernel.hip b/kernel.hip
--- a/kernel.hip
+++ b/kernel.hip
@@ -281,7 +281,7 @@
 typedef unsigned v4u __attribute__((ext_vector_type(4)));
 typedef unsigned v2u __attribute__((ext_vector_type(2)));
 constexpr int D = 1024, NPR = 16384, NSM = 512, M = NPR + NSM, SEQ = 2048, NB = 8, DB = 128, FF = 2816, PLE = 256, NCH = 32;
-constexpr int NWAVES = 8, LDS_BYTES = 147456, NPH = 22;
+constexpr int NWAVES = 8, LDS_BYTES = 147456, NPH = 20;
 constexpr size_t WGU_SZ = (size_t)5632 * 1024 * 2, WDN_SZ = (size_t)1024 * 2816 * 2, WSQ_SZ = (size_t)1024 * 1024 * 2, WPP_SZ = (size_t)1024 * 256 * 2;
 constexpr size_t OFF_WGU = 0, OFF_WDN = OFF_WGU + 4 * WGU_SZ, OFF_WGIN = OFF_WDN + 4 * WDN_SZ, OFF_WHIN = OFF_WGIN + (size_t)3328 * 1024 * 2,
     OFF_WOUT = OFF_WHIN + (size_t)4096 * 1024 * 2, OFF_WPG = OFF_WOUT + 2 * WSQ_SZ, OFF_WPP = OFF_WPG + 2 * WSQ_SZ, OFF_HB = OFF_WPP + 2 * WPP_SZ;
@@ -475,61 +475,120 @@
             *(v4u*)dst = (v4u){pw[0], pw[1], pw[2], pw[3]}; *(v4u*)(dst + 8) = (v4u){pw[4], pw[5], pw[6], pw[7]}; }
     }
 }
-template <bool HG> __device__ __forceinline__ void scan_stream(const bf16* Z, const bf16* AB, const float* DBUF, bf16* O, float* Sout, int sid, int lane) {
-    typedef MX<HG> C; constexpr int H = C::H, DV = C::DV, LDZ = C::LDZ, KC = C::KC, VC = C::VC, VR = C::VR, NVG = C::NVG;
-    const int vg = sid % NVG, bh = sid / NVG, h = bh % H, b = bh / H, r = lane & 15, quad = lane >> 4;
-    f32x4 S[8];
-#pragma unroll
-    for (int i = 0; i < 8; ++i) S[i] = (f32x4){0.f, 0.f, 0.f, 0.f};
-    const int v = 16 * vg + r;
+template <bool HG> __device__ __forceinline__ void scan_block(LAS unsigned char* lds, const bf16* Z, const bf16* AB, const float* DBUF, bf16* OG, const float* gn, float* Sout, int bh, int tid, int w) {
+    typedef MX<HG> C; constexpr int H = C::H, DV = C::DV, LDZ = C::LDZ, KC = C::KC, VC = C::VC, GC = C::GC, VR = C::VR, VW = DV / 8, NG = VW / 16;
+    constexpr int QP = 136, KP = 72, AP = 72, OFF_QE = 0, OFF_KT = 64 * QP * 2, OFF_AA = OFF_KT + 128 * KP * 2, OFF_DD = OFF_AA + 64 * AP * 2, BUFSZ = OFF_DD + 512, OFF_SS = 2 * BUFSZ;
+    static_assert(OFF_SS + 2 * 64 * 8 * 4 <= 131072, "scan LDS map");
+    const int lane = tid & 63, r = lane & 15, quad = lane >> 4, h = bh % H, b = bh / H, vbase = w * VW;
+    f32x4 S[NG][8];
+#pragma unroll
+    for (int vg = 0; vg < NG; ++vg)
+#pragma unroll
+        for (int i = 0; i < 8; ++i) S[vg][i] = (f32x4){0.f, 0.f, 0.f, 0.f};
+    f32x4 gnv[NG];
+#pragma unroll
+    for (int vg = 0; vg < NG; ++vg) gnv[vg] = *(const f32x4*)(gn + vbase + 16 * vg + 4 * quad);
+    unsigned oq[2], ov[NG];
+#pragma unroll
+    for (int i = 0; i < 2; ++i) { const int p = tid + 512 * i, row = p >> 4, c16 = p & 15; oq[i] = (unsigned)(row * LDZ + 8 * c16) * 2u; }
+#pragma unroll
+    for (int vg = 0; vg < NG; ++vg) { const int v = vbase + 16 * vg + r; ov[vg] = (unsigned)((v / VR) * LDZ + (v % VR) * 64 + 8 * quad) * 2u; }
+    unsigned oa = (unsigned)tid * 16u, og = (unsigned)(r * LDZ + 4 * quad) * 2u, oo = (unsigned)(r * 1024 + 4 * quad) * 2u;
+    const char* zq0 = (const char*)(Z + (size_t)b * SEQ * LDZ + h * 128);
+    const char* zv0 = (const char*)(Z + (size_t)b * SEQ * LDZ + VC + h * DV);
+    const char* zg0 = (const char*)(Z + (size_t)b * SEQ * LDZ + GC + h * DV + vbase);
+    const char* ab0 = (const char*)(AB + (size_t)bh * NCH * 4096);
+    const char* db0 = (const char*)(DBUF + (size_t)bh * NCH * 128);
+    char* og0 = (char*)(OG + (size_t)b * SEQ * 1024 + h * DV + vbase);
+    constexpr size_t ZSTEP = (size_t)64 * LDZ * 2;
+    unsigned lq = (unsigned)(r * QP + 4 * quad) * 2u, la = (unsigned)(r * AP + 8 * quad) * 2u, lk = (unsigned)(r * KP + 8 * quad) * 2u, ld = (unsigned)quad * 16u;
+    unsigned sq[2], sk[2];
+#pragma unroll
+    for (int i = 0; i < 2; ++i) { const int p = tid + 512 * i, row = p >> 4, c16 = p & 15; sq[i] = (unsigned)(row * QP + 8 * c16) * 2u; sk[i] = (unsigned)((2 * row + (c16 >> 3)) * KP + 8 * (c16 & 7)) * 2u; }
+    unsigned sa = (unsigned)((tid >> 3) * AP + 8 * (tid & 7)) * 2u;
+    v4u pq[2], pk[2], pa, pd = {0u, 0u, 0u, 0u}; bf16x8 vb[NG][2], vbn[NG][2];
+#define SC_ISSUE(n_) do { const char* zq_ = zq0 + (size_t)(n_) * ZSTEP; const char* zv_ = zv0 + (size_t)(n_) * ZSTEP; \
+        _Pragma("unroll") for (int i = 0; i < 2; ++i) { pq[i] = *(const v4u*)(zq_ + oq[i]); pk[i] = *(const v4u*)(zq_ + KC * 2 + oq[i]); } \
+        pa = *(const v4u*)(ab0 + (size_t)(n_) * 8192 + oa); if (tid < 32) pd = *(const v4u*)(db0 + (size_t)(n_) * 512 + oa); \
+        _Pragma("unroll") for (int vg = 0; vg < NG; ++vg) { vbn[vg][0] = *(const bf16x8*)(zv_ + ov[vg]); vbn[vg][1] = *(const bf16x8*)(zv_ + ov[vg] + 64); } } while (0)
+#define SC_STAGE(buf_) do { LAS unsigned char* bs_ = lds + (buf_) * BUFSZ; \
+        _Pragma("unroll") for (int i = 0; i < 2; ++i) { *(LAS v4u*)(bs_ + OFF_QE + sq[i]) = pq[i]; *(LAS v4u*)(bs_ + OFF_KT + sk[i]) = pk[i]; } \
+        *(LAS v4u*)(bs_ + OFF_AA + sa) = pa; if (tid < 32) *(LAS v4u*)(bs_ + OFF_DD + oa) = pd; } while (0)
+    SC_ISSUE(0); SC_STAGE(0);
+#pragma unroll
+    for (int vg = 0; vg < NG; ++vg) { vb[vg][0] = vbn[vg][0]; vb[vg][1] = vbn[vg][1]; }
+    __syncthreads();
     for (int n = 0; n < NCH; ++n) {
-        const int unit = bh * NCH + n; const size_t tok0 = (size_t)b * SEQ + 64 * n;
-        const bf16* vtp = Z + (tok0 + v / VR) * LDZ + VC + h * DV + (v % VR) * 64 + 8 * quad;
-        const bf16x8 vb0 = *(const bf16x8*)vtp, vb1 = *(const bf16x8*)(vtp + 32);
-        v2u qlo[4][4], qhi[4][4]; bf16x8 af[4][2], kf[8][2]; f32x4 dv[8];
-#pragma unroll
-        for (int tb = 0; tb < 4; ++tb) { const bf16* qp = Z + (tok0 + 16 * tb + r) * LDZ + h * 128 + 4 * quad;
-#pragma unroll
-            for (int ks = 0; ks < 4; ++ks) { qlo[tb][ks] = *(const v2u*)(qp + 32 * ks); qhi[tb][ks] = *(const v2u*)(qp + 32 * ks + 16); }
-            const bf16* ap = AB + (size_t)unit * 4096 + (16 * tb + r) * 64 + 8 * quad;
-            af[tb][0] = *(const bf16x8*)ap; af[tb][1] = *(const bf16x8*)(ap + 32); }
-        __builtin_amdgcn_sched_barrier(0);
-        bf16x8 sb[4];
-#pragma unroll
-        for (int ks = 0; ks < 4; ++ks) { v4u p; p.x = pk2(S[2 * ks][0], S[2 * ks][1]); p.y = pk2(S[2 * ks][2], S[2 * ks][3]); p.z = pk2(S[2 * ks + 1][0], S[2 * ks + 1][1]); p.w = pk2(S[2 * ks + 1][2], S[2 * ks + 1][3]);
-            sb[ks] = __builtin_bit_cast(bf16x8, p); }
-        f32x4 o[4];
-#pragma unroll
-        for (int tb = 0; tb < 4; ++tb) { o[tb] = (f32x4){0.f, 0.f, 0.f, 0.f};
-#pragma unroll
-            for (int ks = 0; ks < 4; ++ks)
-                o[tb] = __builtin_amdgcn_mfma_f32_16x16x32_bf16(__builtin_bit_cast(bf16x8, ((v4u){qlo[tb][ks].x, qlo[tb][ks].y, qhi[tb][ks].x, qhi[tb][ks].y})), sb[ks], o[tb], 0, 0, 0);
-            o[tb] = __builtin_amdgcn_mfma_f32_16x16x32_bf16(af[tb][0], vb0, o[tb], 0, 0, 0);
-            o[tb] = __builtin_amdgcn_mfma_f32_16x16x32_bf16(af[tb][1], vb1, o[tb], 0, 0, 0); }
-        __builtin_amdgcn_sched_barrier(0);
-#pragma unroll
-        for (int kb = 0; kb < 8; ++kb) { const int k = 16 * kb + r; const bf16* kp = Z + (tok0 + (k >> 1)) * LDZ + KC + h * 128 + (k & 1) * 64 + 8 * quad;
-            kf[kb][0] = *(const bf16x8*)kp; kf[kb][1] = *(const bf16x8*)(kp + 32); }
-#pragma unroll
-        for (int kb = 0; kb < 8; ++kb) dv[kb] = *(const f32x4*)(DBUF + (size_t)unit * 128 + 16 * kb + 4 * quad);
-        __builtin_amdgcn_sched_barrier(0);
-#pragma unroll
-        for (int tb = 0; tb < 4; ++tb) { bf16* op = O + (tok0 + 16 * tb + 4 * quad) * 1024 + h * DV + 16 * vg + r;
-            const unsigned p01 = pk2(o[tb][0], o[tb][1]), p23 = pk2(o[tb][2], o[tb][3]);
-            op[0] = (bf16)(p01 & 0xffffu); op[1024] = (bf16)(p01 >> 16); op[2048] = (bf16)(p23 & 0xffffu); op[3072] = (bf16)(p23 >> 16); }
-#pragma unroll
-        for (int kb = 0; kb < 8; ++kb) { S[kb] = S[kb] * dv[kb];
-            S[kb] = __builtin_amdgcn_mfma_f32_16x16x32_bf16(kf[kb][0], vb0, S[kb], 0, 0, 0);
-            S[kb] = __builtin_amdgcn_mfma_f32_16x16x32_bf16(kf[kb][1], vb1, S[kb], 0, 0, 0); }
-    }
-#pragma unroll
-    for (int kb = 0; kb < 8; ++kb)
-#pragma unroll
-        for (int j = 0; j < 4; ++j) Sout[((size_t)bh * 128 + 16 * kb + 4 * quad + j) * DV + v] = S[kb][j];
-}
-template <bool HG> __device__ __forceinline__ void sample_unit(LAS float* wl, const bf16* Z, const float* R, const float* wup, const float* bgk, const float* lowb, const float* S0, float* Sout, bf16* O, int u, int lane) {
-    typedef MX<HG> C; constexpr int H = C::H, DV = C::DV, LDZ = C::LDZ, KC = C::KC, VC = C::VC, NVR = C::NVR;
-    const int vr = u % NVR, bh = u / NVR, h = bh % H, b = bh / H; const size_t m0 = (size_t)NPR + 4 * b;
+        asm volatile("" : "+v"(oq[0]), "+v"(oq[1]), "+v"(oa), "+v"(og), "+v"(oo), "+v"(lq), "+v"(la), "+v"(lk), "+v"(ld), "+v"(sq[0]), "+v"(sq[1]), "+v"(sk[0]), "+v"(sk[1]), "+v"(sa));
+#pragma unroll
+        for (int vg = 0; vg < NG; ++vg) asm volatile("" : "+v"(ov[vg]));
+        if (n + 1 < NCH) SC_ISSUE(n + 1);
+        const LAS unsigned char* bs = lds + (n & 1) * BUFSZ;
+        f32x4 o[NG][4];
+#pragma unroll
+        for (int vg = 0; vg < NG; ++vg)
+#pragma unroll
+            for (int tb = 0; tb < 4; ++tb) o[vg][tb] = (f32x4){0.f, 0.f, 0.f, 0.f};
+#pragma unroll
+        for (int ks = 0; ks < 4; ++ks) { bf16x8 sb[NG];
+#pragma unroll
+            for (int vg = 0; vg < NG; ++vg) { v4u p; p.x = pk2(S[vg][2 * ks][0], S[vg][2 * ks][1]); p.y = pk2(S[vg][2 * ks][2], S[vg][2 * ks][3]); p.z = pk2(S[vg][2 * ks + 1][0], S[vg][2 * ks + 1][1]); p.w = pk2(S[vg][2 * ks + 1][2], S[vg][2 * ks + 1][3]);
+                sb[vg] = __builtin_bit_cast(bf16x8, p); }
+#pragma unroll
+            for (int tb = 0; tb < 4; ++tb) { const LAS unsigned char* qa = bs + OFF_QE + lq + (16 * tb * QP + 32 * ks) * 2;
+                const v2u lo = *(const LAS v2u*)qa, hi = *(const LAS v2u*)(qa + 32); const bf16x8 qf = __builtin_bit_cast(bf16x8, ((v4u){lo.x, lo.y, hi.x, hi.y}));
+#pragma unroll
+                for (int vg = 0; vg < NG; ++vg) o[vg][tb] = __builtin_amdgcn_mfma_f32_16x16x32_bf16(sb[vg], qf, o[vg][tb], 0, 0, 0); } }
+#pragma unroll
+        for (int tb = 0; tb < 4; ++tb) { const LAS unsigned char* aa = bs + OFF_AA + la + 16 * tb * AP * 2; const bf16x8 a0 = *(const LAS bf16x8*)aa, a1 = *(const LAS bf16x8*)(aa + 64);
+#pragma unroll
+            for (int vg = 0; vg < NG; ++vg) { o[vg][tb] = __builtin_amdgcn_mfma_f32_16x16x32_bf16(vb[vg][0], a0, o[vg][tb], 0, 0, 0); o[vg][tb] = __builtin_amdgcn_mfma_f32_16x16x32_bf16(vb[vg][1], a1, o[vg][tb], 0, 0, 0); } }
+#pragma unroll
+        for (int kb = 0; kb < 8; ++kb) { const f32x4 dv = *(const LAS f32x4*)(bs + OFF_DD + ld + 64 * kb);
+            const LAS unsigned char* ka = bs + OFF_KT + lk + 16 * kb * KP * 2; const bf16x8 k0 = *(const LAS bf16x8*)ka, k1 = *(const LAS bf16x8*)(ka + 64);
+#pragma unroll
+            for (int vg = 0; vg < NG; ++vg) { S[vg][kb] = S[vg][kb] * dv; S[vg][kb] = __builtin_amdgcn_mfma_f32_16x16x32_bf16(k0, vb[vg][0], S[vg][kb], 0, 0, 0); S[vg][kb] = __builtin_amdgcn_mfma_f32_16x16x32_bf16(k1, vb[vg][1], S[vg][kb], 0, 0, 0); } }
+        LAS float* ssb = (LAS float*)(lds + OFF_SS + (n & 1) * 2048);
+#pragma unroll
+        for (int tb = 0; tb < 4; ++tb) { float p = 0.f;
+#pragma unroll
+            for (int vg = 0; vg < NG; ++vg) p += (o[vg][tb][0] * o[vg][tb][0] + o[vg][tb][1] * o[vg][tb][1]) + (o[vg][tb][2] * o[vg][tb][2] + o[vg][tb][3] * o[vg][tb][3]);
+            p += __shfl_xor(p, 16); p += __shfl_xor(p, 32);
+            if (quad == 0) ssb[(16 * tb + r) * 8 + w] = p; }
+        const char* zg = zg0 + (size_t)n * ZSTEP;
+        v2u gq[NG][4];
+#pragma unroll
+        for (int tb = 0; tb < 4; ++tb) { const char* zgt = zg + (size_t)tb * 16 * LDZ * 2;
+#pragma unroll
+            for (int vg = 0; vg < NG; ++vg) gq[vg][tb] = *(const v2u*)(zgt + og + 32 * vg); }
+        if (n + 1 < NCH) { SC_STAGE((n + 1) & 1);
+#pragma unroll
+            for (int vg = 0; vg < NG; ++vg) { vb[vg][0] = vbn[vg][0]; vb[vg][1] = vbn[vg][1]; } }
+        __syncthreads();
+        char* ogn = og0 + (size_t)n * 64 * 1024 * 2;
+#pragma unroll
+        for (int tb = 0; tb < 4; ++tb) { const f32x4 s0 = *(const LAS f32x4*)(ssb + (16 * tb + r) * 8), s1 = *(const LAS f32x4*)(ssb + (16 * tb + r) * 8 + 4);
+            const float tot = ((s0[0] + s0[1]) + (s0[2] + s0[3])) + ((s1[0] + s1[1]) + (s1[2] + s1[3])); const float rinv = rsqrtf(tot * (1.0f / DV) + 1e-6f);
+            char* ogt = ogn + (size_t)tb * 16 * 1024 * 2;
+#pragma unroll
+            for (int vg = 0; vg < NG; ++vg) { const float g0 = bflo(gq[vg][tb].x), g1 = bfhi(gq[vg][tb].x), g2 = bflo(gq[vg][tb].y), g3 = bfhi(gq[vg][tb].y);
+                const f32x4 y = o[vg][tb] * rinv * gnv[vg]; v2u pw; pw.x = pk2(y[0] * g0 * sigm(g0), y[1] * g1 * sigm(g1)); pw.y = pk2(y[2] * g2 * sigm(g2), y[3] * g3 * sigm(g3));
+                *(v2u*)(ogt + oo + 32 * vg) = pw; } }
+    }
+#undef SC_ISSUE
+#undef SC_STAGE
+    int ln2 = lane; asm volatile("" : "+v"(ln2));
+    float* so = Sout + (size_t)bh * 128 * DV + vbase; const unsigned os = (unsigned)((4 * (ln2 >> 4)) * DV + (ln2 & 15));
+#pragma unroll
+    for (int vg = 0; vg < NG; ++vg)
+#pragma unroll
+        for (int kb = 0; kb < 8; ++kb)
+#pragma unroll
+            for (int j = 0; j < 4; ++j) so[os + (16 * kb + j) * DV + 16 * vg] = S[vg][kb][j];
+}
+template <bool HG> __device__ __forceinline__ void sample_head(LAS float* wl, const bf16* Z, const float* R, const float* wup, const float* bgk, const float* lowb, const float* gn, const float* S0, float* Sout, bf16* OG, int bh, int lane) {
+    typedef MX<HG> C; constexpr int H = C::H, DV = C::DV, LDZ = C::LDZ, KC = C::KC, VC = C::VC, GC = C::GC, E = DV / 64;
+    const int h = bh % H, b = bh / H; const size_t m0 = (size_t)NPR + 4 * b;
     float pa[10];
 #pragma unroll
     for (int i = 0; i < 10; ++i) pa[i] = 0.f;
@@ -556,40 +615,46 @@
     }
 #pragma unroll
     for (int i = 0; i < 10; ++i) pa[i] = wave_sum(pa[i]);
-    float vv[4], o[4];
-#pragma unroll
-    for (int s = 0; s < 4; ++s) vv[s] = bf2f(Z[(m0 + s) * LDZ + VC + h * DV + 64 * vr + lane]);
+    float vv[4][E], o[4][E], gg[4][E];
+#pragma unroll
+    for (int s = 0; s < 4; ++s) { const bf16* zr = Z + (m0 + s) * LDZ + h * DV + E * lane;
+        if constexpr (E == 4) { const v2u x = *(const v2u*)(zr + VC), y = *(const v2u*)(zr + GC); vv[s][0] = bflo(x.x); vv[s][1] = bfhi(x.x); vv[s][2] = bflo(x.y); vv[s][3] = bfhi(x.y); gg[s][0] = bflo(y.x); gg[s][1] = bfhi(y.x); gg[s][2] = bflo(y.y); gg[s][3] = bfhi(y.y); }
+        else { const unsigned x = *(const unsigned*)(zr + VC), y = *(const unsigned*)(zr + GC); vv[s][0] = bflo(x); vv[s][1] = bfhi(x); gg[s][0] = bflo(y); gg[s][1] = bfhi(y); } }
     { int idx = 0;
 #pragma unroll
-        for (int t = 0; t < 4; ++t) { o[t] = 0.f;
-#pragma unroll
-            for (int s = 0; s <= t; ++s) o[t] += pa[idx++] * vv[s]; } }
+        for (int t = 0; t < 4; ++t) {
+#pragma unroll
+            for (int e = 0; e < E; ++e) o[t][e] = 0.f;
+#pragma unroll
+            for (int s = 0; s <= t; ++s) { const float p = pa[idx++];
+#pragma unroll
+                for (int e = 0; e < E; ++e) o[t][e] += p * vv[s][e]; } } }
     LDS_WAIT();
-    const float* sp = S0 + ((size_t)bh * 128) * DV + 64 * vr + lane; float* dp = Sout + ((size_t)bh * 128) * DV + 64 * vr + lane;
+    const float* sp = S0 + ((size_t)bh * 128) * DV + E * lane; float* dp = Sout + ((size_t)bh * 128) * DV + E * lane;
 #pragma unroll 8
-    for (int k = 0; k < 128; ++k) { const float s0 = sp[(size_t)k * DV]; const f32x4 q4 = *(const LAS f32x4*)(wl + k * 12), k4 = *(const LAS f32x4*)(wl + k * 12 + 4); const float d = wl[k * 12 + 8];
-        o[0] += q4[0] * s0; o[1] += q4[1] * s0; o[2] += q4[2] * s0; o[3] += q4[3] * s0;
-        dp[(size_t)k * DV] = d * s0 + ((k4[0] * vv[0] + k4[1] * vv[1]) + (k4[2] * vv[2] + k4[3] * vv[3])); }
-#pragma unroll
-    for (int t = 0; t < 4; ++t) O[(m0 + t) * 1024 + h * DV + 64 * vr + lane] = (bf16)(pk2(o[t], 0.f) & 0xffffu);
+    for (int k = 0; k < 128; ++k) { const f32x4 q4 = *(const LAS f32x4*)(wl + k * 12), k4 = *(const LAS f32x4*)(wl + k * 12 + 4); const float d = wl[k * 12 + 8];
+        float s0[E];
+        if constexpr (E == 4) { const f32x4 x = *(const f32x4*)(sp + (size_t)k * DV); s0[0] = x[0]; s0[1] = x[1]; s0[2] = x[2]; s0[3] = x[3]; }
+        else { const v2u x = *(const v2u*)(sp + (size_t)k * DV); s0[0] = __uint_as_float(x.x); s0[1] = __uint_as_float(x.y); }
+        float sn[E];
+#pragma unroll
+        for (int e = 0; e < E; ++e) { o[0][e] += q4[0] * s0[e]; o[1][e] += q4[1] * s0[e]; o[2][e] += q4[2] * s0[e]; o[3][e] += q4[3] * s0[e];
+            sn[e] = d * s0[e] + ((k4[0] * vv[0][e] + k4[1] * vv[1][e]) + (k4[2] * vv[2][e] + k4[3] * vv[3][e])); }
+        if constexpr (E == 4) *(f32x4*)(dp + (size_t)k * DV) = (f32x4){sn[0], sn[1], sn[2], sn[3]};
+        else { v2u x; x.x = __float_as_uint(sn[0]); x.y = __float_as_uint(sn[1]); *(v2u*)(dp + (size_t)k * DV) = x; } }
+    float gv[E];
+#pragma unroll
+    for (int e = 0; e < E; ++e) gv[e] = gn[E * lane + e];
+#pragma unroll
+    for (int t = 0; t < 4; ++t) { float ss = 0.f;
+#pragma unroll
+        for (int e = 0; e < E; ++e) ss += o[t][e] * o[t][e];
+        ss = wave_sum(ss); const float rinv = rsqrtf(ss * (1.0f / DV) + 1e-6f); float y[E];
+#pragma unroll
+        for (int e = 0; e < E; ++e) y[e] = o[t][e] * rinv * gv[e] * (gg[t][e] * sigm(gg[t][e]));
+        bf16* op = OG + (m0 + t) * 1024 + h * DV + E * lane;
+        if constexpr (E == 4) { v2u pw; pw.x = pk2(y[0], y[1]); pw.y = pk2(y[2], y[3]); *(v2u*)op = pw; } else { *(unsigned*)op = pk2(y[0], y[1]); } }
     LDS_WAIT();
-}
-template <bool HG> __device__ __forceinline__ void gate_phase(const bf16* Z, bf16* O, const float* gn, int gw, int ngw, int lane) {
-    typedef MX<HG> C; constexpr int H = C::H, DV = C::DV, LDZ = C::LDZ, GC = C::GC, E = DV / 64;
-    for (int task = gw; task < M * H; task += ngw) { const int m = task / H, h = task % H;
-        bf16* op = O + (size_t)m * 1024 + h * DV + E * lane; const bf16* gp = Z + (size_t)m * LDZ + GC + h * DV + E * lane;
-        float x[E], g[E];
-        if constexpr (E == 4) { const v2u xo = *(const v2u*)op, go = *(const v2u*)gp; x[0] = bflo(xo.x); x[1] = bfhi(xo.x); x[2] = bflo(xo.y); x[3] = bfhi(xo.y); g[0] = bflo(go.x); g[1] = bfhi(go.x); g[2] = bflo(go.y); g[3] = bfhi(go.y); }
-        else { const unsigned xo = *(const unsigned*)op, go = *(const unsigned*)gp; x[0] = bflo(xo); x[1] = bfhi(xo); g[0] = bflo(go); g[1] = bfhi(go); }
-        float ss = 0.f;
-#pragma unroll
-        for (int e = 0; e < E; ++e) ss += x[e] * x[e];
-        ss = wave_sum(ss); const float rinv = rsqrtf(ss * (1.0f / DV) + 1e-6f);
-        float y[E];
-#pragma unroll
-        for (int e = 0; e < E; ++e) y[e] = x[e] * rinv * gn[E * lane + e] * (g[e] * sigm(g[e]));
-        if constexpr (E == 4) { v2u w; w.x = pk2(y[0], y[1]); w.y = pk2(y[2], y[3]); *(v2u*)op = w; } else { *(unsigned*)op = pk2(y[0], y[1]); }
-    }
 }
 template <int NKS> __device__ __forceinline__ void mini_acc(f32x4 (&acc)[2][4], const bf16* ap, size_t lda, const bf16* bp, size_t ldb) {
 #pragma unroll
@@ -735,8 +800,8 @@
     const int ph_lo = a.ph_lo, ph_hi = a.ph_hi;
     for (int ph_ = ph_lo; ph_ < ph_hi; ++ph_) {
 #if PROBE_MODE
-      const int kk_ = (ph_ - 1) % 10; const bool mid_ = ph_ > 0 && ph_ < NPH - 1;
-      const int nrep = (PROBE_MODE == 1 && ph_ == 0) || (PROBE_MODE == 2 && mid_ && (kk_ == 0 || kk_ == 7)) || (PROBE_MODE == 3 && mid_ && kk_ == 2) || (PROBE_MODE == 4 && mid_ && kk_ == 4) ? 2 : 1;
+      const int kk_ = (ph_ - 1) % 9; const bool mid_ = ph_ > 0 && ph_ < NPH - 1;
+      const int nrep = (PROBE_MODE == 1 && ph_ == 0) || (PROBE_MODE == 2 && mid_ && (kk_ == 0 || kk_ == 6)) || (PROBE_MODE == 3 && mid_ && kk_ == 2) || (PROBE_MODE == 4 && mid_ && kk_ == 4) ? 2 : 1;
       for (int rep = 0; rep < nrep; ++rep) {
 #else
       {
@@ -756,22 +821,23 @@
 #pragma unroll
                 for (int j = 0; j < 4; ++j) { const f32x4 wv = *((const f32x4*)fw + lane + 64 * j); hr[lane + 64 * j] = v[j] * rinv * wv; } }
         } else {
-            const int li = (ph - 1) / 10, k = (ph - 1) % 10, cur = li;
+            const int li = (ph - 1) / 9, k = (ph - 1) % 9, cur = li;
             bf16* hb = (bf16*)(ws + OFF_HB + cur * HB_SZ); bf16* ob = (bf16*)(ws + OFF_HB + (cur ^ 1) * HB_SZ);
             float* rs0 = (float*)(ws + OFF_RS); float* rs1 = (float*)(ws + OFF_RS + RS_SZ); float* Rb = (float*)(ws + OFF_R);
             bf16* big = (bf16*)(ws + OFF_BIG);
-            if (k == 0 || k == 7) { MK_TID();
-                const int f = k == 7; pg8::Gemm g{hb, (const bf16*)(ws + OFF_WGU + (li * 2 + f) * WGU_SZ), M, 2 * FF, D};
+            if (k == 0 || k == 6) { MK_TID();
+                const int f = k == 6; pg8::Gemm g{hb, (const bf16*)(ws + OFF_WGU + (li * 2 + f) * WGU_SZ), M, 2 * FF, D};
                 pg8::StaticOrder S; S.init(M, 2 * FF, G, bid); pg8::EpiSwiglu E{big, FF, rs0};
                 pg8::gemm_phase<pg8::EpiSwiglu, pg8::StaticOrder, true, true>(lds, g, S, E, tid);
-            } else if (k == 1 || k == 8 || k == 6) { MK_TID();
+            } else if (k == 1 || k == 7 || k == 5) { MK_TID();
                 pg8::Gemm g; float alpha; float* rso;
-                if (k == 6) { g = pg8::Gemm{ob, (const bf16*)(ws + OFF_WOUT + li * WSQ_SZ), M, D, D}; alpha = 1.0f; rso = rs0; }
-                else { const int f = k == 8; g = pg8::Gemm{big, (const bf16*)(ws + OFF_WDN + (li * 2 + f) * WDN_SZ), M, D, FF}; alpha = 0.5f; rso = rs1; }
+                if (k == 5) { g = pg8::Gemm{ob, (const bf16*)(ws + OFF_WOUT + li * WSQ_SZ), M, D, D}; alpha = 1.0f; rso = rs0; }
+                else { const int f = k == 7; g = pg8::Gemm{big, (const bf16*)(ws + OFF_WDN + (li * 2 + f) * WDN_SZ), M, D, FF}; alpha = 0.5f; rso = rs1; }
                 g.M = NPR; pg8::StaticOrder S; S.init(NPR, D, G, bid); pg8::EpiResid E{hbuf, hb, rso, alpha};
                 pg8::gemm_phase<pg8::EpiResid, pg8::StaticOrder, true, true>(lds, g, S, E, tid);
-                int tid2 = tid; asm volatile("" : "+v"(tid2));
-                if (k == 6) mini_gemm<0, D>(lds, g.A, g.Bt, nullptr, nullptr, hbuf, hb, nullptr, rso, alpha, tid2, bid, G);
+                unsigned ones2_ = ~0u; asm volatile("" : "+s"(ones2_));
+                const int tid2 = wave * 64 + (int)__builtin_amdgcn_mbcnt_hi(ones2_, __builtin_amdgcn_mbcnt_lo(ones2_, 0u));
+                if (k == 5) mini_gemm<0, D>(lds, g.A, g.Bt, nullptr, nullptr, hbuf, hb, nullptr, rso, alpha, tid2, bid, G);
                 else mini_gemm<0, FF>(lds, g.A, g.Bt, nullptr, nullptr, hbuf, hb, nullptr, rso, alpha, tid2, bid, G);
             } else if (k == 2) { MK_TID();
                 const int N = li ? 4096 : 3328; pg8::Gemm g{hb, (const bf16*)(ws + (li ? OFF_WHIN : OFF_WGIN)), M, N, D};
@@ -781,30 +847,32 @@
                 if (li == 0) prep_phase<false>(lds, big, Rb, ap->in[11], ap->in[12], ap->in[18], (bf16*)(ws + OFF_AB), (float*)(ws + OFF_DB), tid, bid, G);
                 else prep_phase<true>(lds, big, Rb, ap->in[11], ap->in[12], ap->in[18], (bf16*)(ws + OFF_AB), (float*)(ws + OFF_DB), tid, bid, G);
             } else if (k == 4) { MK_TID();
-                if (wave < 2) {
-                    for (int sid = bid * 2 + wave; sid < 512; sid += G * 2) {
-                        if (li == 0) scan_stream<false>(big, (const bf16*)(ws + OFF_AB), (const float*)(ws + OFF_DB), ob, hbuf + OUT_GP, sid, lane);
-                        else scan_stream<true>(big, (const bf16*)(ws + OFF_AB), (const float*)(ws + OFF_DB), ob, hbuf + OUT_HP, sid, lane);
-                    }
-                } else {
-                    LAS float* wl = (LAS float*)(lds + wave * 8192);
-                    for (int u = bid * 6 + (wave - 2); u < 2048; u += G * 6) {
-                        if (li == 0) sample_unit<false>(wl, big, Rb, ap->in[11], ap->in[12], ap->in[18], ap->in[2], hbuf + OUT_GS, ob, u, lane);
-                        else sample_unit<true>(wl, big, Rb, ap->in[11], ap->in[12], ap->in[18], ap->in[3], hbuf + OUT_HS, ob, u, lane);
+                const int NBH = li ? 64 : 32;
+                if (bid < NBH || G <= NBH) {
+                    for (int bh = bid; bh < NBH; bh += G) {
+                        if (li == 0) scan_block<false>(lds, big, (const bf16*)(ws + OFF_AB), (const float*)(ws + OFF_DB), ob, ap->in[13], hbuf + OUT_GP, bh, tid, wave);
+                        else scan_block<true>(lds, big, (const bf16*)(ws + OFF_AB), (const float*)(ws + OFF_DB), ob, ap->in[16], hbuf + OUT_HP, bh, tid, wave);
+                        __syncthreads();
                     }
                 }
-            } else if (k == 5) { MK_TID();
-                if (li == 0) gate_phase<false>(big, ob, ap->in[13], gw, NGW, lane); else gate_phase<true>(big, ob, ap->in[16], gw, NGW, lane);
+                if (bid >= NBH || G <= NBH) {
+                    LAS float* wl = (LAS float*)(lds + wave * 8192);
+                    const int nsb = G <= NBH ? G : G - NBH, sb0 = G <= NBH ? bid : bid - NBH;
+                    for (int u = sb0 * NWAVES + wave; u < DB * (li ? 8 : 4); u += nsb * NWAVES) {
+                        if (li == 0) sample_head<false>(wl, big, Rb, ap->in[11], ap->in[12], ap->in[18], ap->in[13], ap->in[2], hbuf + OUT_GS, ob, u, lane);
+                        else sample_head<true>(wl, big, Rb, ap->in[11], ap->in[12], ap->in[18], ap->in[16], ap->in[3], hbuf + OUT_HS, ob, u, lane);
+                    }
+                }
             } else { MK_TID();
                 float* pp = (float*)(ws + OFF_BIG);
                 { pg8::Gemm g{(const bf16*)(ws + OFF_PB + li * PB_SZ), (const bf16*)(ws + OFF_WPP + li * WPP_SZ), NPR, D, PLE};
                   pg8::StaticOrder S; S.init(NPR, D, G, bid); pg8::EpiStoreF32 E{pp};
                   pg8::gemm_phase<pg8::EpiStoreF32, pg8::StaticOrder, true, true>(lds, g, S, E, tid); }
-                { int tid2 = tid; asm volatile("" : "+v"(tid2));
+                { unsigned ones2_ = ~0u; asm volatile("" : "+s"(ones2_)); const int tid2 = wave * 64 + (int)__builtin_amdgcn_mbcnt_hi(ones2_, __builtin_amdgcn_mbcnt_lo(ones2_, 0u));
                   pg8::Gemm g{hb, (const bf16*)(ws + OFF_WPG + li * WSQ_SZ), NPR, D, D};
                   pg8::StaticOrder S; S.init(NPR, D, G, bid); pg8::EpiPle E{hbuf, ob, rs1, rs0, pp};
                   pg8::gemm_phase<pg8::EpiPle, pg8::StaticOrder, true, true>(lds, g, S, E, tid2); }
-                { int tid3 = tid; asm volatile("" : "+v"(tid3));
+                { unsigned ones3_ = ~0u; asm volatile("" : "+s"(ones3_)); const int tid3 = wave * 64 + (int)__builtin_amdgcn_mbcnt_hi(ones3_, __builtin_amdgcn_mbcnt_lo(ones3_, 0u));
                   mini_gemm<1, D>(lds, hb, (const bf16*)(ws + OFF_WPG + li * WSQ_SZ), (const bf16*)(ws + OFF_PB + li * PB_SZ), (const bf16*)(ws + OFF_WPP + li * WPP_SZ), hbuf, ob, rs1, rs0, 0.f, tid3, bid, G); }
             }
         }
```

After: 2.645 ms. 6.3% less time.
